# Kernel tuning notes

Hardware: AMD Instinct MI355X
Metric: run time of the kernel (lower is better)

## Reference

```python
"""Hybrid decoder block (Hymba-style parallel head groups): native sparse attention group + RWKV-7 time-mix group sharing one combined input projection and one output projection, followed by a gated ConvFFN.

Input  x: (BATCH, SEQ, D_MODEL) float32. Output: (BATCH, SEQ, D_MODEL).
"""
import math
import jax
import jax.numpy as jnp
from jax import lax
import numpy as np

D_MODEL = 1024
BATCH = 2
SEQ = 8192
DEPTH = 1

HEAD_DIM = 64
NSA_HEADS = 8
NSA_KV_GROUPS = 2
NSA_HPG = NSA_HEADS // NSA_KV_GROUPS
RWKV_HEADS = 8
D_NSA = NSA_HEADS * HEAD_DIM
D_RWKV = RWKV_HEADS * HEAD_DIM
D_MIX = D_NSA + D_RWKV
D_KV = NSA_KV_GROUPS * HEAD_DIM
CMP_BLOCK = 32
CMP_STRIDE = 16
CMP_HIDDEN = 128
SEL_BLOCK = 64
SEL_TOPN = 16
WINDOW = 512
Q_BLOCK = 128
N_BUCKETS = 32
MAX_DISTANCE = 128
LORA_W = 64
LORA_A = 64
LORA_G = 128
D_FF = 2816
CONV_W = 3
NORM_EPS = 1e-6
GN_EPS = 64e-5
NEG_INF = -1e30
FORCE_SCORE = 1e9
NSA_SPLITS = (D_NSA, D_KV, D_KV, D_KV, D_KV, D_KV, D_KV, 3 * NSA_HEADS)
RWKV_SPLITS = (D_RWKV, D_RWKV, D_RWKV, LORA_W, LORA_A, LORA_G)
D_NSA_IN = sum(NSA_SPLITS)
D_RWKV_IN = sum(RWKV_SPLITS)
D_IN = D_NSA_IN + D_RWKV_IN


def rmsnorm(x, g, eps=NORM_EPS):
    xf = x.astype(jnp.float32)
    y = xf * lax.rsqrt(jnp.mean(xf * xf, axis=-1, keepdims=True) + eps)
    return (y * g).astype(x.dtype)


def t5_bucket(dist):
    n = jnp.maximum(dist, 0)
    max_exact = N_BUCKETS // 2
    nf = jnp.maximum(n, 1).astype(jnp.float32)
    large = max_exact + (jnp.log(nf / max_exact) / math.log(MAX_DISTANCE / max_exact)
                         * (N_BUCKETS - max_exact)).astype(jnp.int32)
    large = jnp.minimum(large, N_BUCKETS - 1)
    return jnp.where(n < max_exact, n, large)


def token_shift(z):
    return jnp.pad(z, ((0, 0), (1, 0), (0, 0)))[:, :-1]


def causal_dwconv(z, w, b):
    T = z.shape[1]
    zp = jnp.pad(z, ((0, 0), (CONV_W - 1, 0), (0, 0)))
    return b + sum(zp[:, i:i + T] * w[i] for i in range(CONV_W))


def compress(kv, pos, w1, b1, w2, b2):
    B, T, G, dh = kv.shape
    nc = (T - CMP_BLOCK) // CMP_STRIDE + 1
    idx = jnp.arange(nc)[:, None] * CMP_STRIDE + jnp.arange(CMP_BLOCK)[None, :]
    blk = kv[:, idx] + pos[None, None, :, None, :]
    blk = blk.transpose(0, 1, 3, 2, 4).reshape(B, nc, G, CMP_BLOCK * dh)
    return jax.nn.gelu(blk @ w1 + b1) @ w2 + b2


def nsa_attention(q, k_cmp, v_cmp, k_sel, v_sel, k_win, v_win, gates, rel_bias):
    B, T = q.shape[0], q.shape[1]
    G, R, dh = NSA_KV_GROUPS, NSA_HPG, HEAD_DIM
    nc = k_cmp.shape[1]
    ns = T // SEL_BLOCK
    n_top = min(SEL_TOPN, ns)
    scale = dh ** -0.5
    bias_grq = rel_bias.reshape(N_BUCKETS, G, R)
    bias_gbr = bias_grq.transpose(1, 0, 2)
    cmp_start = jnp.arange(nc) * CMP_STRIDE
    cmp_end = cmp_start + CMP_BLOCK - 1
    sel_start = jnp.arange(ns) * SEL_BLOCK
    overlap = ((cmp_start[:, None] < sel_start[None, :] + SEL_BLOCK)
               & (cmp_end[:, None] >= sel_start[None, :])).astype(jnp.float32)
    ks_blk = k_sel.reshape(B, ns, SEL_BLOCK, G, dh).transpose(0, 3, 1, 2, 4)
    vs_blk = v_sel.reshape(B, ns, SEL_BLOCK, G, dh).transpose(0, 3, 1, 2, 4)
    kw_pad = jnp.pad(k_win, ((0, 0), (WINDOW, 0), (0, 0), (0, 0)))
    vw_pad = jnp.pad(v_win, ((0, 0), (WINDOW, 0), (0, 0), (0, 0)))
    b_ix = jnp.arange(B)[:, None, None, None]
    g_ix = jnp.arange(G)[None, :, None, None]
    blk_ix = jnp.arange(SEL_BLOCK)
    win_ix = jnp.arange(Q_BLOCK + WINDOW)
    sel_ix = jnp.arange(ns)[None, :]

    def query_block(qb):
        q0 = qb * Q_BLOCK
        t = q0 + jnp.arange(Q_BLOCK)
        qq = lax.dynamic_slice_in_dim(q, q0, Q_BLOCK, axis=1).reshape(B, Q_BLOCK, G, R, dh)
        gg = lax.dynamic_slice_in_dim(gates, q0, Q_BLOCK, axis=1).reshape(B, Q_BLOCK, G, R, 3)

        d_c = t[:, None] - cmp_end[None, :]
        m_c = d_c >= 0
        l_c = (jnp.einsum('bqgrd,bcgd->bgrqc', qq, k_cmp).astype(jnp.float32) * scale
               + bias_grq[t5_bucket(d_c)].transpose(2, 3, 0, 1))
        p_c = jax.nn.softmax(jnp.where(m_c, l_c, NEG_INF), axis=-1) * m_c
        o_c = jnp.einsum('bgrqc,bcgd->bqgrd', p_c.astype(v_cmp.dtype), v_cmp)

        imp = jnp.einsum('bgrqc,cn->bgqn', p_c, overlap)
        cur = (t // SEL_BLOCK)[:, None]
        forced = (sel_ix == 0) | (sel_ix == cur) | (sel_ix == cur - 1)
        score = jnp.where(sel_start[None, :] <= t[:, None],
                          jnp.where(forced, FORCE_SCORE, imp), NEG_INF)
        _, top_idx = lax.top_k(score, n_top)
        k_s = ks_blk[b_ix, g_ix, top_idx].reshape(B, G, Q_BLOCK, n_top * SEL_BLOCK, dh)
        v_s = vs_blk[b_ix, g_ix, top_idx].reshape(B, G, Q_BLOCK, n_top * SEL_BLOCK, dh)
        s_pos = (top_idx[..., None] * SEL_BLOCK + blk_ix).reshape(B, G, Q_BLOCK, n_top * SEL_BLOCK)
        d_s = t[None, None, :, None] - s_pos
        m_s = (d_s >= 0)[:, :, None]
        l_s = (jnp.einsum('bqgrd,bgqkd->bgrqk', qq, k_s).astype(jnp.float32) * scale
               + bias_gbr[g_ix, t5_bucket(d_s)].transpose(0, 1, 4, 2, 3))
        p_s = jax.nn.softmax(jnp.where(m_s, l_s, NEG_INF), axis=-1)
        o_s = jnp.einsum('bgrqk,bgqkd->bqgrd', p_s.astype(v_s.dtype), v_s)

        k_w = lax.dynamic_slice_in_dim(kw_pad, q0, Q_BLOCK + WINDOW, axis=1)
        v_w = lax.dynamic_slice_in_dim(vw_pad, q0, Q_BLOCK + WINDOW, axis=1)
        s_w = q0 - WINDOW + win_ix
        d_w = t[:, None] - s_w[None, :]
        m_w = (d_w >= 0) & (d_w < WINDOW) & (s_w[None, :] >= 0)
        l_w = (jnp.einsum('bqgrd,bkgd->bgrqk', qq, k_w).astype(jnp.float32) * scale
               + bias_grq[t5_bucket(d_w)].transpose(2, 3, 0, 1))
        p_w = jax.nn.softmax(jnp.where(m_w, l_w, NEG_INF), axis=-1)
        o_w = jnp.einsum('bgrqk,bkgd->bqgrd', p_w.astype(v_w.dtype), v_w)

        o = gg[..., 0:1] * o_c + gg[..., 1:2] * o_s + gg[..., 2:3] * o_w
        return o.reshape(B, Q_BLOCK, D_NSA)

    out = lax.map(query_block, jnp.arange(T // Q_BLOCK))
    return out.transpose(1, 0, 2, 3).reshape(B, T, D_NSA)


def _wkv7_step(state, inp):
    r, w, k, v, a, b = inp
    sa = jnp.einsum('bhvk,bhk->bhv', state, a)
    state = state * w[:, :, None, :] + sa[..., None] * b[:, :, None, :] + v[..., None] * k[:, :, None, :]
    return state, jnp.einsum('bhvk,bhk->bhv', state, r)


def rwkv7_time_mix(feats, w0, w2, a0, a2, g2, k_k, k_a, r_k, ln_w, ln_b):
    B, T, _ = feats.shape
    H, N = RWKV_HEADS, HEAD_DIM
    r, k, v, xw, xa, xg = jnp.split(feats, np.cumsum(RWKV_SPLITS)[:-1].tolist(), axis=-1)
    w = -jax.nn.softplus(-(w0 + jnp.tanh(xw) @ w2)) - 0.5
    decay = jnp.exp(-jnp.exp(w.astype(jnp.float32)))
    a = jax.nn.sigmoid(a0 + xa @ a2)
    g = jax.nn.sigmoid(xg) @ g2

    def heads(z):
        return z.reshape(B, T, H, N).astype(jnp.float32)

    kk = heads(k * k_k)
    kk = kk / jnp.maximum(jnp.sqrt(jnp.sum(kk * kk, axis=-1, keepdims=True)), 1e-12)
    k = k * (1.0 + (a - 1.0) * k_a)
    rh, kh, vh, ah = heads(r), heads(k), heads(v), heads(a)
    xs = tuple(z.transpose(1, 0, 2, 3) for z in (rh, heads(decay), kh, vh, -kk, kk * ah))
    state0 = jnp.zeros((B, H, N, N), jnp.float32)
    _, y = lax.scan(_wkv7_step, state0, xs)
    y = y.transpose(1, 0, 2, 3)
    mu = jnp.mean(y, axis=-1, keepdims=True)
    var = jnp.mean(jnp.square(y - mu), axis=-1, keepdims=True)
    y = ((y - mu) * lax.rsqrt(var + GN_EPS)).reshape(B, T, D_RWKV) * ln_w + ln_b
    bonus = jnp.sum(rh * kh * r_k, axis=-1, keepdims=True) * vh
    y = (y + bonus.reshape(B, T, D_RWKV)) * g
    return y.astype(feats.dtype)


def setup_inputs(seed: int = 0) -> dict:
    key = jax.random.key(seed)
    ks = list(jax.random.split(key, 32))
    L = DEPTH

    def nrm(shape, scale):
        return scale * jax.random.normal(ks.pop(), shape, jnp.float32)

    def unif(shape, lo, hi):
        return jax.random.uniform(ks.pop(), shape, jnp.float32, minval=lo, maxval=hi)

    return {
        'x': nrm((BATCH, SEQ, D_MODEL), 1.0),
        'norm1_g': 1.0 + nrm((L, D_MODEL), 0.02),
        'w_in': nrm((L, D_MODEL, D_IN), D_MODEL ** -0.5),
        'q_norm_g': 1.0 + nrm((L, HEAD_DIM), 0.02),
        'k_norm_g': 1.0 + nrm((L, 3, HEAD_DIM), 0.02),
        'cmp_pos': nrm((L, 2, CMP_BLOCK, HEAD_DIM), 0.02),
        'cmp_w1': nrm((L, 2, CMP_BLOCK * HEAD_DIM, CMP_HIDDEN), (CMP_BLOCK * HEAD_DIM) ** -0.5),
        'cmp_b1': nrm((L, 2, CMP_HIDDEN), 0.02),
        'cmp_w2': nrm((L, 2, CMP_HIDDEN, HEAD_DIM), CMP_HIDDEN ** -0.5),
        'cmp_b2': nrm((L, 2, HEAD_DIM), 0.02),
        'rel_bias': nrm((N_BUCKETS, NSA_HEADS), 0.5),
        'rwkv_mu': unif((L, D_RWKV_IN), 0.0, 1.0),
        'w0': unif((L, D_RWKV), -6.0, -1.0),
        'w2': nrm((L, LORA_W, D_RWKV), 0.1 * LORA_W ** -0.5),
        'a0': nrm((L, D_RWKV), 0.1),
        'a2': nrm((L, LORA_A, D_RWKV), 0.5 * LORA_A ** -0.5),
        'g2': nrm((L, LORA_G, D_RWKV), LORA_G ** -0.5),
        'k_k': 0.85 + nrm((L, D_RWKV), 0.02),
        'k_a': 1.0 + nrm((L, D_RWKV), 0.02),
        'r_k': nrm((L, RWKV_HEADS, HEAD_DIM), 0.1),
        'ln_x_w': 1.0 + nrm((L, D_RWKV), 0.02),
        'ln_x_b': nrm((L, D_RWKV), 0.02),
        'w_out': nrm((L, D_MIX, D_MODEL), D_MIX ** -0.5),
        'norm2_g': 1.0 + nrm((L, D_MODEL), 0.02),
        'ffn_up': nrm((L, D_MODEL, 2 * D_FF), D_MODEL ** -0.5),
        'conv_w': nrm((L, CONV_W, 2 * D_FF), CONV_W ** -0.5),
        'conv_b': nrm((L, 2 * D_FF), 0.02),
        'ffn_down': nrm((L, D_FF, D_MODEL), D_FF ** -0.5),
    }


def reference(x, norm1_g, w_in, q_norm_g, k_norm_g, cmp_pos, cmp_w1, cmp_b1, cmp_w2, cmp_b2,
              rel_bias, rwkv_mu, w0, w2, a0, a2, g2, k_k, k_a, r_k, ln_x_w, ln_x_b,
              w_out, norm2_g, ffn_up, conv_w, conv_b, ffn_down):
    B, T, _ = x.shape
    G, H, dh = NSA_KV_GROUPS, NSA_HEADS, HEAD_DIM
    nsa_cuts = np.cumsum(NSA_SPLITS)[:-1].tolist()

    def kv_heads(z):
        return z.reshape(B, T, G, dh)

    for l in range(DEPTH):
        h = rmsnorm(x, norm1_g[l])
        proj = h @ w_in[l]
        q, kc, vc, ksl, vsl, kwn, vwn, gl = jnp.split(proj[..., :D_NSA_IN], nsa_cuts, axis=-1)
        q = rmsnorm(q.reshape(B, T, H, dh), q_norm_g[l])
        k_cmp = rmsnorm(compress(kv_heads(kc), cmp_pos[l, 0], cmp_w1[l, 0], cmp_b1[l, 0],
                                 cmp_w2[l, 0], cmp_b2[l, 0]), k_norm_g[l, 0])
        v_cmp = compress(kv_heads(vc), cmp_pos[l, 1], cmp_w1[l, 1], cmp_b1[l, 1],
                         cmp_w2[l, 1], cmp_b2[l, 1])
        k_sel = rmsnorm(kv_heads(ksl), k_norm_g[l, 1])
        k_win = rmsnorm(kv_heads(kwn), k_norm_g[l, 2])
        gates = jax.nn.sigmoid(gl).reshape(B, T, H, 3)
        o_nsa = nsa_attention(q, k_cmp, v_cmp, k_sel, kv_heads(vsl), k_win, kv_heads(vwn),
                              gates, rel_bias)

        rw = proj[..., D_NSA_IN:]
        rw = rw + (token_shift(rw) - rw) * rwkv_mu[l]
        o_rwkv = rwkv7_time_mix(rw, w0[l], w2[l], a0[l], a2[l], g2[l], k_k[l], k_a[l],
                                r_k[l], ln_x_w[l], ln_x_b[l])
        x = x + jnp.concatenate([o_nsa, o_rwkv], axis=-1) @ w_out[l]

        h = rmsnorm(x, norm2_g[l])
        u = causal_dwconv(h @ ffn_up[l], conv_w[l], conv_b[l])
        u_val, u_gate = jnp.split(u, 2, axis=-1)
        x = x + (jax.nn.silu(u_gate) * u_val) @ ffn_down[l]
    return x
```

## Files before the change

kernel.hip:

```cpp
#include <hip/hip_runtime.h>
#include <hip/hip_cooperative_groups.h>
#include <cstdio>
#include <cstdint>
namespace cg = cooperative_groups;

#define MK_LAS __attribute__((address_space(3)))
constexpr int MK_TIDTAB = 147456 - 512;
__device__ __forceinline__ int mk_slot() { return (int)(__builtin_amdgcn_s_getreg((5 << 11) | 4) & 63u); }
__device__ __forceinline__ void mk_tid_init() { if ((threadIdx.x & 63u) == 0u) *(volatile MK_LAS int*)(MK_TIDTAB + 4 * mk_slot()) = (int)(threadIdx.x >> 6); }
__device__ __forceinline__ int mk_tid() { const int w = __builtin_amdgcn_readfirstlane(*(volatile MK_LAS int*)(MK_TIDTAB + 4 * mk_slot())); int l; asm volatile("v_mbcnt_lo_u32_b32 %0, -1, 0\n\tv_mbcnt_hi_u32_b32 %0, -1, %0" : "=v"(l)); return w * 64 + l; }
namespace pg8 {
#define PG8_LAS __attribute__((address_space(3)))
typedef unsigned short bf16_t;
typedef short bf16x8 __attribute__((ext_vector_type(8)));
typedef float f32x4 __attribute__((ext_vector_type(4)));
typedef unsigned u32x4 __attribute__((ext_vector_type(4)));
constexpr int BM = 256, BK = 64, HALF = 128, HTB = HALF * BK * 2  , STAGE_BYTES = 8 * HTB, NXCD = 8, WGM = 8;

__host__ __device__ __forceinline__ int lds_byte(int r, int c) { const int st = (r >> 4) * 2 + (c >> 5), rr = r & 15, cc = c & 31, ob = rr * 64 + cc * 2; return st * 1024 + (ob ^ (((ob >> 9) & 1) << 5)); }
__host__ __device__ __forceinline__ void stage_rc(int b, int& R, int& C) { const int st = b / 1024, sb = b % 1024, swz = sb ^ (((sb >> 9) & 1) << 5); R = (st >> 1) * 16 + swz / 64; C = (st & 1) * 32 + (swz % 64) / 2; }
__host__ __device__ __forceinline__ int perm32(int rho) { const int n = rho >> 4, i = rho & 15; return 8 * (i >> 2) + 4 * n + (i & 3); }

struct Unit { int pm, pn; };
struct Gemm { const bf16_t* A; const bf16_t* Bt; int M, N, K; };

struct StaticOrder {
    int nM, nN, nwg, G, c;
    __host__ __device__ void init(int M, int N, int G_, int c_) { nM = M / BM; nN = N / BM; nwg = nM * nN; G = G_; c = c_; }
    __host__ __device__ bool next(int i, Unit& u) const {
        const long L = (long)i * G + c; if (L >= nwg) return false;
        int wgid = (int)L; { const int q = nwg / NXCD, r = nwg % NXCD, xcd = wgid % NXCD, off = wgid / NXCD; wgid = (xcd < r ? xcd * (q + 1) : r * (q + 1) + (xcd - r) * q) + off; }
        const int nig = WGM * nN, gid = wgid / nig, fm = gid * WGM, gsz = (nM - fm) < WGM ? (nM - fm) : WGM;
        u.pm = fm + ((wgid % nig) % gsz); u.pn = (wgid % nig) / gsz; return true;
    }
    __device__ __forceinline__ void a_ready(const Unit&) const {}
    __device__ __forceinline__ void done(const Unit&) const {}
};

__device__ __forceinline__ unsigned cvt_pk_bf16(float lo, float hi) { unsigned r; asm volatile("v_cvt_pk_bf16_f32 %0, %1, %2" : "=v"(r) : "v"(lo), "v"(hi)); return r; }
typedef float f32x2 __attribute__((ext_vector_type(2)));
__device__ __forceinline__ f32x2 gelu_pk(f32x2 v) {
    const f32x2 av = __builtin_elementwise_abs(v), d = av * 0.2316418882f + 1.0f;
    f32x2 t; t.x = __builtin_amdgcn_rcpf(d.x); t.y = __builtin_amdgcn_rcpf(d.y);
    f32x2 q = t * 0.5307027145f + (-0.7265760135f); q = q * t + 0.7107068705f; q = q * t + (-0.142248368f); q = q * t + 0.127414796f; q = q * t;
    const f32x2 s = (v * v) * (-0.72134752044f);
    f32x2 e; e.x = __builtin_amdgcn_exp2f(s.x); e.y = __builtin_amdgcn_exp2f(s.y);
    const f32x2 m = v * (q * e), r = v - m;
    f32x2 o; o.x = v.x < 0.f ? m.x : r.x; o.y = v.y < 0.f ? m.y : r.y; return o;
}

template <int ACT  > struct EpiBf16 {
    static constexpr bool PERM = true, AFTER_DRAIN = false; static_assert(ACT == 0 || ACT == 1, "EpiBf16: ACT is 0 (none) or 1 (gelu_pk)");
    bf16_t* O; int ldc; const float* bias; int split_cols; size_t split_stride; float scale0;
    __device__ __forceinline__ void operator()(const f32x4 (&acc)[2][2][4][2], const Unit& u, int wr, int wc, int fr, int fq) const {
        const int row0 = u.pm * BM + wr * 64 + fr; int colt = u.pn * BM; bf16_t* base = O;
        float sc = 1.f; if (split_cols) { const int t = colt / split_cols; base += (size_t)t * split_stride; colt -= t * split_cols; if (t == 0) sc = scale0; }
        const int col0 = colt + wc * 32 + 8 * fq, bcol0 = u.pn * BM + wc * 32 + 8 * fq;
        f32x4 bv[2][2];
#pragma unroll
        for (int bj = 0; bj < 2; ++bj)
#pragma unroll
            for (int n = 0; n < 2; ++n) bv[bj][n] = bias ? *(const f32x4*)(bias + bcol0 + bj * HALF + 4 * n) : (f32x4){0.f, 0.f, 0.f, 0.f};
#pragma unroll
        for (int ai = 0; ai < 2; ++ai)
#pragma unroll
            for (int m = 0; m < 4; ++m) { bf16_t* rowp = base + (size_t)(row0 + ai * HALF + m * 16) * ldc + col0;
#pragma unroll
                for (int bj = 0; bj < 2; ++bj) { f32x4 v0 = acc[ai][bj][m][0] + bv[bj][0], v1 = acc[ai][bj][m][1] + bv[bj][1];
                    if (ACT == 1) { f32x2 a = gelu_pk((f32x2){v0[0], v0[1]}), b = gelu_pk((f32x2){v0[2], v0[3]}), c = gelu_pk((f32x2){v1[0], v1[1]}), d = gelu_pk((f32x2){v1[2], v1[3]});
                        v0 = (f32x4){a.x, a.y, b.x, b.y}; v1 = (f32x4){c.x, c.y, d.x, d.y}; }
                    v0 = v0 * sc; v1 = v1 * sc; u32x4 w; w.x = cvt_pk_bf16(v0[0], v0[1]); w.y = cvt_pk_bf16(v0[2], v0[3]); w.z = cvt_pk_bf16(v1[0], v1[1]); w.w = cvt_pk_bf16(v1[2], v1[3]);
                    *(u32x4*)(rowp + bj * HALF) = w; } }
    }
};
struct EpiResF32 {
    static constexpr bool PERM = false, AFTER_DRAIN = false;
    const float* base; float* out; int ldc;
    __device__ __forceinline__ void operator()(const f32x4 (&acc)[2][2][4][2], const Unit& u, int wr, int wc, int fr, int fq) const {
        const int row0 = u.pm * BM + wr * 64 + fr, col0 = u.pn * BM + wc * 32 + 4 * fq;
#pragma unroll
        for (int ai = 0; ai < 2; ++ai)
#pragma unroll
            for (int m = 0; m < 4; ++m) { const size_t off = (size_t)(row0 + ai * HALF + m * 16) * ldc + col0;
#pragma unroll
                for (int bj = 0; bj < 2; ++bj)
#pragma unroll
                    for (int n = 0; n < 2; ++n) { const f32x4 b = *(const f32x4*)(base + off + bj * HALF + n * 16); *(f32x4*)(out + off + bj * HALF + n * 16) = b + acc[ai][bj][m][n]; } }
    }
};
struct EpiConvGate {
    static constexpr bool PERM = true, AFTER_DRAIN = false;
    bf16_t* ACT2; const float* cw; const float* cb;
    __device__ __forceinline__ void operator()(f32x4 (&acc)[2][2][4][2], const Unit& u, int wr, int wc, int fr, int fq) const {
        const int b = u.pm / 33, it = u.pm % 33, tb = it * 252 - 2 + wr * 126 + fr * 8, j0 = 128 * u.pn + 32 * wc + 8 * fq;
        if (tb < 0) {
#pragma unroll
            for (int bj = 0; bj < 2; ++bj)
#pragma unroll
                for (int n = 0; n < 2; ++n) { acc[0][bj][0][n] = (f32x4){0.f, 0.f, 0.f, 0.f}; acc[0][bj][1][n] = (f32x4){0.f, 0.f, 0.f, 0.f}; } }
#pragma unroll
        for (int n = 0; n < 2; ++n) {
            const f32x4 bv = *(const f32x4*)(cb + j0 + 4 * n), bg = *(const f32x4*)(cb + 2816 + j0 + 4 * n);
            f32x4 wv[3], wg[3];
#pragma unroll
            for (int k = 0; k < 3; ++k) { wv[k] = *(const f32x4*)(cw + k * 5632 + j0 + 4 * n); wg[k] = *(const f32x4*)(cw + k * 5632 + 2816 + j0 + 4 * n); }
            f32x4 hv[2], hg[2];
#pragma unroll
            for (int e = 0; e < 4; ++e) {
                hv[0][e] = __int_as_float(__builtin_amdgcn_update_dpp(0, __float_as_int(acc[1][0][2][n][e]), 0x111, 0xf, 0xf, false));
                hv[1][e] = __int_as_float(__builtin_amdgcn_update_dpp(0, __float_as_int(acc[1][0][3][n][e]), 0x111, 0xf, 0xf, false));
                hg[0][e] = __int_as_float(__builtin_amdgcn_update_dpp(0, __float_as_int(acc[1][1][2][n][e]), 0x111, 0xf, 0xf, false));
                hg[1][e] = __int_as_float(__builtin_amdgcn_update_dpp(0, __float_as_int(acc[1][1][3][n][e]), 0x111, 0xf, 0xf, false)); }
#pragma unroll
            for (int o = 0; o < 8; ++o) {
                const int t = tb + o; const bool ok = (o >= 2 || fr > 0) && t >= 0 && t < 8192;
                const f32x4 v2 = (o >= 2) ? acc[(o - 2) >> 2][0][(o - 2) & 3][n] : hv[o & 1], v1 = (o >= 1) ? acc[(o - 1) >> 2][0][(o - 1) & 3][n] : hv[1], v0 = acc[o >> 2][0][o & 3][n];
                const f32x4 g2 = (o >= 2) ? acc[(o - 2) >> 2][1][(o - 2) & 3][n] : hg[o & 1], g1 = (o >= 1) ? acc[(o - 1) >> 2][1][(o - 1) & 3][n] : hg[1], g0 = acc[o >> 2][1][o & 3][n];
                const f32x4 uv = bv + wv[0] * v2 + wv[1] * v1 + wv[2] * v0, ug = bg + wg[0] * g2 + wg[1] * g1 + wg[2] * g0;
                float r[4];
#pragma unroll
                for (int e = 0; e < 4; ++e) r[e] = ug[e] * __builtin_amdgcn_rcpf(1.f + __expf(-ug[e])) * uv[e];
                unsigned long long w = (unsigned long long)cvt_pk_bf16(r[0], r[1]) | ((unsigned long long)cvt_pk_bf16(r[2], r[3]) << 32);
                if (ok) *(unsigned long long*)(ACT2 + ((size_t)b * 8192 + t) * 2816 + j0 + 4 * n) = w;
            }
        }
    }
};
struct EpiProj {
    static constexpr bool PERM = true, AFTER_DRAIN = false; static constexpr float QS = 0.125f * 1.4426950408889634f;
    bf16_t* Q; bf16_t* SLAB;   bf16_t* RW; float* GATES; const float* qg; const float* kg;
    __device__ __forceinline__ void operator()(const f32x4 (&acc)[2][2][4][2], const Unit& u, int wr, int wc, int fr, int fq) const {
        const int grp = 4 * u.pn + wc;
        if (grp >= 49) return;
        const int row0 = u.pm * BM + wr * 64 + fr, d0 = 8 * fq;
        int kind; const float* g = nullptr;
        if (grp < 8) { kind = 1; g = qg; } else if (grp < 20) { const int which = (grp - 8) >> 1; kind = (which == 2 || which == 4) ? 1 : 0; g = kg + (which == 2 ? 64 : 128); } else if (grp == 20) kind = 2; else kind = 0;
        float gv[16];
        if (kind == 1) {
#pragma unroll
            for (int i = 0; i < 8; ++i) { gv[i] = g[d0 + i]; gv[8 + i] = g[32 + d0 + i]; }
        }
#pragma unroll
        for (int ai = 0; ai < 2; ++ai)
#pragma unroll
            for (int m = 0; m < 4; ++m) {
                const int row = row0 + ai * HALF + m * 16;
                f32x4 v0 = acc[ai][0][m][0], v1 = acc[ai][0][m][1], v2 = acc[ai][1][m][0], v3 = acc[ai][1][m][1];
                if (kind == 2) {
                    if (fq < 3) { float* gp = GATES + (size_t)row * 32 + d0;
                        f32x4 a, b;
#pragma unroll
                        for (int i = 0; i < 4; ++i) { a[i] = 1.f / (1.f + __expf(-v0[i])); b[i] = 1.f / (1.f + __expf(-v1[i])); }
                        *(f32x4*)gp = a; *(f32x4*)(gp + 4) = b; }
                    continue;
                }
                if (kind == 1) {
                    float ss = 0.f;
#pragma unroll
                    for (int i = 0; i < 4; ++i) ss += v0[i] * v0[i] + v1[i] * v1[i] + v2[i] * v2[i] + v3[i] * v3[i];
                    ss += __shfl_xor(ss, 16); ss += __shfl_xor(ss, 32);
                    const float s = rsqrtf(ss * (1.f / 64.f) + 1e-6f);
#pragma unroll
                    for (int i = 0; i < 4; ++i) { v0[i] *= s * gv[i]; v1[i] *= s * gv[4 + i]; v2[i] *= s * gv[8 + i]; v3[i] *= s * gv[12 + i]; }
                    if (grp < 8) { v0 = v0 * QS; v1 = v1 * QS; v2 = v2 * QS; v3 = v3 * QS; }
                }
                bf16_t* p;
                if (grp < 8) p = Q + (size_t)row * 512 + grp * 64;
                else if (grp < 20) { const int sl = grp - 8; p = SLAB + ((size_t)(sl >> 1) * 4 + (size_t)((row >> 13) * 2 + (sl & 1))) * (8192 * 64) + (size_t)(row & 8191) * 64; }
                else p = RW + (size_t)row * 1792 + (grp - 21) * 64;
                u32x4 w0, w1; w0.x = cvt_pk_bf16(v0[0], v0[1]); w0.y = cvt_pk_bf16(v0[2], v0[3]); w0.z = cvt_pk_bf16(v1[0], v1[1]); w0.w = cvt_pk_bf16(v1[2], v1[3]);
                w1.x = cvt_pk_bf16(v2[0], v2[1]); w1.y = cvt_pk_bf16(v2[2], v2[3]); w1.z = cvt_pk_bf16(v3[0], v3[1]); w1.w = cvt_pk_bf16(v3[2], v3[3]);
                *(u32x4*)(p + d0) = w0; *(u32x4*)(p + 32 + d0) = w1;
            }
    }
};
template <class Epi, class Sched, bool ALIGN_EPI = false, bool SP2 = false, int ROWMAP = 0>
__device__ __forceinline__ void gemm_phase(PG8_LAS unsigned char* lds, const Gemm g, const Sched& S, const Epi& E) {
    const int tid = mk_tid(), wid = __builtin_amdgcn_readfirstlane(tid >> 6), lane = tid & 63, wr = wid >> 2, wc = wid & 3, fr = lane & 15, fq = lane >> 4;
    const int K = g.K, nt = K / BK;
    unsigned voffA[2], voffB[2];
#pragma unroll
    for (int i = 0; i < 2; ++i) { int R, C; stage_rc(tid * 16 + i * 8192, R, C); const int Rb = Epi::PERM ? ((R & ~31) + perm32(R & 31)) : R;
        const int Ra = ROWMAP ? ((R >> 6) * 126 + (R & 15) * 8 + ((R >> 4) & 3)) : R;
        voffA[i] = (unsigned)(Ra * K + C) * 2u; voffB[i] = (unsigned)(Rb * K + C) * 2u; }
    const size_t kstep = (size_t)(BK * 2);
    const size_t hstep = (size_t)HALF * K * 2;
    const size_t tstep = 2 * hstep;
    const size_t hstepA = ROWMAP ? (size_t)4 * K * 2 : hstep;
#define PG8_ABASE(pm) (ROWMAP ? ((long)(((pm) / 33) * 8192 + ((pm) % 33) * 252 - 2) * (long)K * 2) : (long)((size_t)(pm) * tstep))
    const unsigned ldsw = (unsigned)wid * 1024u;
    const int aoff = lds_byte(wr * 64 + fr, fq * 8), boff = lds_byte(wc * 32 + fr, fq * 8);
#define PG8_SA(b, h) (((b) * 2 + (h)) * HTB)
#define PG8_SB(b, h) ((4 + (b) * 2 + (h)) * HTB)
#define PG8_STAGE(bufoff, gbase, voff) do { _Pragma("unroll") for (int _i = 0; _i < 2; ++_i) \
        __builtin_amdgcn_global_load_lds((const unsigned*)((const char*)(gbase) + (voff)[_i]), (PG8_LAS unsigned*)(lds + (bufoff) + ldsw + _i * 8192), 16, 0, 0); } while (0)
#define PG8_LDA(dst, b, h) do { _Pragma("unroll") for (int m = 0; m < 4; ++m) _Pragma("unroll") for (int k = 0; k < 2; ++k) dst[m][k] = *(const PG8_LAS bf16x8*)(lds + PG8_SA(b, h) + aoff + m * 2048 + k * 1024); } while (0)
#define PG8_LDB(dst, b, h) do { _Pragma("unroll") for (int n = 0; n < 2; ++n) _Pragma("unroll") for (int k = 0; k < 2; ++k) dst[n][k] = *(const PG8_LAS bf16x8*)(lds + PG8_SB(b, h) + boff + n * 2048 + k * 1024); } while (0)
#define PG8_MMA(ai, bj, At, Bt) do { __builtin_amdgcn_s_setprio(1); _Pragma("unroll") for (int m = 0; m < 4; ++m) _Pragma("unroll") for (int n = 0; n < 2; ++n) _Pragma("unroll") for (int k = 0; k < 2; ++k) \
        acc[ai][bj][m][n] = __builtin_amdgcn_mfma_f32_16x16x32_bf16(Bt[n][k], At[m][k], acc[ai][bj][m][n], 0, 0, 0); __builtin_amdgcn_s_setprio(0); } while (0)
#define PG8_WAIT_V(n) asm volatile("s_waitcnt vmcnt(" #n ")" ::: "memory")
#define PG8_WAIT_L(n) asm volatile("s_waitcnt lgkmcnt(" #n ")" ::: "memory")
#define PG8_BAR __builtin_amdgcn_s_barrier()
#define PG8_SCHED __builtin_amdgcn_sched_barrier(0)
    Unit cur, nxt; int ui = 0;
    if (!S.next(0, cur)) return;
    f32x4 acc[2][2][4][2];
#pragma unroll
    for (int a = 0; a < 2; ++a)
#pragma unroll
        for (int b = 0; b < 2; ++b)
#pragma unroll
            for (int m = 0; m < 4; ++m)
#pragma unroll
                for (int n = 0; n < 2; ++n) acc[a][b][m][n] = (f32x4){0.f, 0.f, 0.f, 0.f};
    bf16x8 At[4][2], B0[2][2], B1[2][2];
    const char* cA = (const char*)g.A + PG8_ABASE(cur.pm); const char* cB = (const char*)g.Bt + (size_t)cur.pn * tstep;
    S.a_ready(cur);
    if constexpr (SP2) {
        PG8_STAGE(PG8_SB(0, 0), cB, voffB); PG8_STAGE(PG8_SB(0, 1), cB + hstep, voffB); PG8_STAGE(PG8_SA(0, 0), cA, voffA); PG8_STAGE(PG8_SA(0, 1), cA + hstepA, voffA);
        if (wr == 1) PG8_BAR;
        PG8_WAIT_V(2); PG8_BAR;
        PG8_STAGE(PG8_SB(1, 0), cB + kstep, voffB); PG8_STAGE(PG8_SA(1, 0), cA + kstep, voffA); PG8_STAGE(PG8_SB(1, 1), cB + hstep + kstep, voffB);
        PG8_WAIT_V(6); PG8_BAR;
    } else {
        PG8_STAGE(PG8_SB(0, 0), cB, voffB); PG8_STAGE(PG8_SA(0, 0), cA, voffA); PG8_STAGE(PG8_SB(0, 1), cB + hstep, voffB); PG8_STAGE(PG8_SA(0, 1), cA + hstepA, voffA);
        if (wr == 1) PG8_BAR;
        PG8_WAIT_V(4); PG8_BAR;
        PG8_STAGE(PG8_SB(1, 0), cB + kstep, voffB); PG8_STAGE(PG8_SA(1, 0), cA + kstep, voffA); PG8_STAGE(PG8_SB(1, 1), cB + hstep + kstep, voffB);
        PG8_WAIT_V(6); PG8_BAR;
    }
    for (;;) {
        const bool has_next = S.next(ui + 1, nxt);
        const char* nA = has_next ? (const char*)g.A + PG8_ABASE(nxt.pm) : cA; const char* nB = has_next ? (const char*)g.Bt + (size_t)nxt.pn * tstep : cB;
        for (int t = 0; t < nt; t += 2) {
            const bool last = (t == nt - 2);
            const char* a1 = cA + (size_t)(t + 1) * kstep;
            const char* a2 = last ? nA : cA + (size_t)(t + 2) * kstep; const char* b2 = last ? nB : cB + (size_t)(t + 2) * kstep;
            const char* a3 = a2 + kstep; const char* b3 = b2 + kstep;
            if (last && has_next) S.a_ready(nxt);
            if constexpr (SP2) {
            PG8_LDB(B0, 0, 0); PG8_LDB(B1, 0, 1); PG8_SCHED; PG8_LDA(At, 0, 0); PG8_STAGE(PG8_SA(1, 1), a1 + hstepA, voffA);
            PG8_WAIT_V(8); PG8_WAIT_L(0); PG8_BAR; PG8_MMA(0, 0, At, B0); PG8_MMA(0, 1, At, B1); PG8_BAR; PG8_SCHED;
            PG8_LDA(At, 0, 1); PG8_STAGE(PG8_SB(0, 0), b2, voffB); PG8_STAGE(PG8_SB(0, 1), b2 + hstep, voffB); PG8_STAGE(PG8_SA(0, 0), a2, voffA);
            PG8_WAIT_V(8); PG8_WAIT_L(0); PG8_BAR; PG8_MMA(1, 0, At, B0); PG8_MMA(1, 1, At, B1); PG8_BAR; PG8_SCHED;
            PG8_LDB(B0, 1, 0); PG8_LDB(B1, 1, 1); PG8_SCHED; PG8_LDA(At, 1, 0); PG8_STAGE(PG8_SA(0, 1), a2 + hstepA, voffA);
            PG8_WAIT_V(8); PG8_WAIT_L(0); PG8_BAR; PG8_MMA(0, 0, At, B0); PG8_MMA(0, 1, At, B1); PG8_BAR; PG8_SCHED;
            PG8_LDA(At, 1, 1); PG8_STAGE(PG8_SB(1, 0), b3, voffB); PG8_STAGE(PG8_SB(1, 1), b3 + hstep, voffB); PG8_STAGE(PG8_SA(1, 0), a3, voffA);
            PG8_WAIT_V(8); PG8_WAIT_L(0); PG8_BAR; PG8_MMA(1, 0, At, B0); PG8_MMA(1, 1, At, B1); PG8_BAR; PG8_SCHED;
            } else {
            PG8_LDB(B0, 0, 0); PG8_SCHED; PG8_LDA(At, 0, 0); PG8_STAGE(PG8_SA(1, 1), a1 + hstepA, voffA);
            PG8_WAIT_L(8); PG8_BAR; PG8_WAIT_L(0); PG8_MMA(0, 0, At, B0); PG8_BAR; PG8_SCHED;
            PG8_LDB(B1, 0, 1); PG8_STAGE(PG8_SB(0, 0), b2, voffB);
            PG8_BAR; PG8_WAIT_L(0); PG8_MMA(0, 1, At, B1); PG8_BAR;
            PG8_LDA(At, 0, 1); PG8_STAGE(PG8_SA(0, 0), a2, voffA);
            PG8_BAR; PG8_WAIT_L(0); PG8_MMA(1, 0, At, B0); PG8_BAR; PG8_SCHED;
            PG8_STAGE(PG8_SB(0, 1), b2 + hstep, voffB);
            PG8_WAIT_V(6); PG8_BAR; PG8_MMA(1, 1, At, B1); PG8_BAR;
            PG8_LDB(B0, 1, 0); PG8_SCHED; PG8_LDA(At, 1, 0); PG8_STAGE(PG8_SA(0, 1), a2 + hstepA, voffA);
            PG8_WAIT_L(8); PG8_BAR; PG8_WAIT_L(0); PG8_MMA(0, 0, At, B0); PG8_BAR; PG8_SCHED;
            PG8_LDB(B1, 1, 1); PG8_STAGE(PG8_SB(1, 0), b3, voffB);
            PG8_BAR; PG8_WAIT_L(0); PG8_MMA(0, 1, At, B1); PG8_BAR;
            PG8_LDA(At, 1, 1); PG8_STAGE(PG8_SA(1, 0), a3, voffA);
            PG8_BAR; PG8_WAIT_L(0); PG8_MMA(1, 0, At, B0); PG8_BAR; PG8_SCHED;
            PG8_STAGE(PG8_SB(1, 1), b3 + hstep, voffB);
            PG8_WAIT_V(6); PG8_BAR; PG8_MMA(1, 1, At, B1); PG8_BAR;
            }
        }
        if constexpr (ALIGN_EPI) { if (wr == 0) PG8_BAR; }
        if constexpr (!Epi::AFTER_DRAIN) { E(acc, cur, wr, wc, fr, fq); S.done(cur); }
        if (!has_next) break;
#pragma unroll
        for (int a = 0; a < 2; ++a)
#pragma unroll
            for (int b = 0; b < 2; ++b)
#pragma unroll
                for (int m = 0; m < 4; ++m)
#pragma unroll
                    for (int n = 0; n < 2; ++n) acc[a][b][m][n] = (f32x4){0.f, 0.f, 0.f, 0.f};
        cur = nxt; cA = nA; cB = nB; ++ui;
        if constexpr (ALIGN_EPI) { if (wr == 1) PG8_BAR; }
    }
    PG8_WAIT_V(0);
    if constexpr (!ALIGN_EPI) { if (wr == 0) PG8_BAR; }
    PG8_BAR;
    if constexpr (Epi::AFTER_DRAIN) { E.fused(acc, cur, wr, wc, fr, fq, lds, wid, lane); S.done(cur); }
#undef PG8_ABASE
#undef PG8_SA
#undef PG8_SB
#undef PG8_STAGE
#undef PG8_LDA
#undef PG8_LDB
#undef PG8_MMA
#undef PG8_WAIT_V
#undef PG8_WAIT_L
#undef PG8_BAR
#undef PG8_SCHED
}
}

namespace nsa {
#define NLAS __attribute__((address_space(3)))
typedef short bf16x8 __attribute__((ext_vector_type(8)));
typedef short s16x4 __attribute__((ext_vector_type(4)));
typedef float f32x16 __attribute__((ext_vector_type(16)));
typedef unsigned u32x4 __attribute__((ext_vector_type(4)));
typedef short v4i16_t __attribute__((ext_vector_type(4)));
typedef unsigned short bf16;
typedef float f32x2_t __attribute__((ext_vector_type(2))); typedef __bf16 bf16x2_t __attribute__((ext_vector_type(2)));

constexpr float LOG2E = 1.4426950408889634f;
constexpr float QSCALE = 0.125f * LOG2E;
constexpr float NEGBIG = -1e30f;
constexpr int L_K = 0, L_V = 16384, L_IMP = 32768, L_SELM = 65536, L_TAB = 66560, L_WSF = 69120, L_OST = 71168, L_BYTES = 136704;
constexpr int TOPN = 16;

struct Tensors { const bf16* Q; const bf16* KS; const bf16* VS; const bf16* KW; const bf16* VW; const bf16* KC; const bf16* VC; const float* gates; const float* rel_bias; bf16* MIX; };

__device__ __forceinline__ int crow(int r, int hi) { return (r & 3) + 8 * (r >> 2) + 4 * hi; }
__device__ __forceinline__ int t5bucket(int n) {
  if (n < 16) return n < 0 ? 0 : n;
  if (n >= 128) return 31;
  int v = 16 + (int)(logf((float)n / 16.f) / 2.0794415416798357f * 16.f);
  return v > 31 ? 31 : v;
}
__device__ __forceinline__ unsigned cvtpk(float lo, float hi) { f32x2_t v = {lo, hi}; bf16x2_t b = __builtin_convertvector(v, bf16x2_t); return __builtin_bit_cast(unsigned, b); }
__device__ __forceinline__ void dma16(const void* g, NLAS unsigned char* l) { __builtin_amdgcn_global_load_lds((const unsigned*)g, (NLAS unsigned*)l, 16, 0, 0); }
__device__ __forceinline__ s16x4 vtr(const NLAS unsigned char* p) { return __builtin_bit_cast(s16x4, __builtin_amdgcn_ds_read_tr16_b64_v4i16((NLAS v4i16_t*)p)); }
__device__ __forceinline__ void lds_add(NLAS unsigned* p, unsigned v) { (void)__hip_atomic_fetch_add(p, v, __ATOMIC_RELAXED, __HIP_MEMORY_SCOPE_WORKGROUP); }
#define NSA_WAITBAR() asm volatile("s_waitcnt vmcnt(0) lgkmcnt(0)\n\ts_barrier" ::: "memory")

__device__ __forceinline__ void issue_tile(NLAS unsigned char* lds, int slot, const bf16* Kb, const bf16* Vb, int row0, int wid, int lane, bool withV) {
  dma16(Kb + (size_t)(row0 + lane) * 64 + wid * 8, lds + L_K + slot * 8192 + wid * 1024);
  if (withV) dma16(Vb + (size_t)(row0 + 16 * (wid & 3) + (lane >> 2)) * 64 + (wid >> 2) * 32 + (lane & 3) * 8, lds + L_V + slot * 8192 + wid * 1024);
}

template <int PASS>
__device__ __forceinline__ void tile_compute(NLAS unsigned char* lds, int slot, const bf16x8 (&qr)[4], f32x16& o0, f32x16& o1, float& mhat, float& lsum,
                                             float cbase, bool lanesel, bool near, int dq, int step, int dmax, const NLAS float* tabr,
                                             float invl, NLAS unsigned* impq, int nbase, NLAS float* wsf, int lane) {
  const int r32 = lane & 31, hi = lane >> 5;
  const float cinit = lanesel ? (cbase - mhat) : NEGBIG;
  f32x16 p0, p1;
#pragma unroll
  for (int r = 0; r < 16; ++r) { p0[r] = cinit; p1[r] = cinit; }
  {
    const NLAS unsigned char* kb = lds + L_K + slot * 8192 + hi * 1024 + r32 * 16;
#pragma unroll
    for (int d0 = 0; d0 < 4; ++d0) {
      const bf16x8 b0 = *(const NLAS bf16x8*)(kb + d0 * 2048), b1 = *(const NLAS bf16x8*)(kb + d0 * 2048 + 512);
      p0 = __builtin_amdgcn_mfma_f32_32x32x16_bf16(b0, qr[d0], p0, 0, 0, 0);
      p1 = __builtin_amdgcn_mfma_f32_32x32x16_bf16(b1, qr[d0], p1, 0, 0, 0);
    }
  }
  if (near) {
#pragma unroll
    for (int r = 0; r < 16; ++r) {
      const int kk = crow(r, hi);
      { const int d = dq - step * kk; const bool vis = (d >= 0) && (d < dmax); const int idx = d < 0 ? 0 : (d > 128 ? 128 : d); const float v = p0[r] + tabr[idx]; p0[r] = vis ? v : NEGBIG; }
      { const int d = dq - step * (kk + 32); const bool vis = (d >= 0) && (d < dmax); const int idx = d < 0 ? 0 : (d > 128 ? 128 : d); const float v = p1[r] + tabr[idx]; p1[r] = vis ? v : NEGBIG; }
    }
  }
  if (PASS != 2) {
    float a = fmaxf(fmaxf(p0[0], p0[1]), p1[0]), b = fmaxf(fmaxf(p0[2], p0[3]), p1[1]); a = fmaxf(fmaxf(a, p1[2]), p1[3]);
#pragma unroll
    for (int r = 4; r < 16; r += 4) { a = fmaxf(fmaxf(a, p0[r]), p0[r + 1]); b = fmaxf(fmaxf(b, p0[r + 2]), p0[r + 3]); a = fmaxf(fmaxf(a, p1[r]), p1[r + 1]); b = fmaxf(fmaxf(b, p1[r + 2]), p1[r + 3]); }
    float rm = fmaxf(a, b);
    { auto rr = __builtin_amdgcn_permlane32_swap(__float_as_uint(rm), __float_as_uint(rm), false, false); rm = fmaxf(__uint_as_float(rr[0]), __uint_as_float(rr[1])); }
    if (__any(rm > 8.f)) {
      const float dl = fmaxf(rm, 0.f); mhat += dl;
#pragma unroll
      for (int r = 0; r < 16; ++r) { p0[r] -= dl; p1[r] -= dl; }
      const float f = __builtin_amdgcn_exp2f(-dl); lsum *= f;
      if (PASS == 0) {
        if (hi == 0) wsf[r32] = f;
        asm volatile("s_waitcnt lgkmcnt(0)" ::: "memory");
#pragma unroll
        for (int r = 0; r < 16; ++r) { const float fr = wsf[crow(r, hi)]; o0[r] *= fr; o1[r] *= fr; }
        asm volatile("s_waitcnt lgkmcnt(0)" ::: "memory");
      }
    }
  }
#pragma unroll
  for (int r = 0; r < 16; ++r) { p0[r] = __builtin_amdgcn_exp2f(p0[r]); p1[r] = __builtin_amdgcn_exp2f(p1[r]); }
  if (PASS == 2) {
#pragma unroll
    for (int r = 0; r < 16; ++r) { p0[r] *= invl; p1[r] *= invl; }
    if (impq) {
#pragma unroll
      for (int a = 0; a < 4; ++a) {
        { const int n = nbase + 2 * a + hi; const float gs = (p0[4 * a] + p0[4 * a + 1]) + (p0[4 * a + 2] + p0[4 * a + 3]);
          lds_add(impq + n, (unsigned)(gs * 1048576.f + 0.5f)); if (n + 1 < 128) lds_add(impq + n + 1, (unsigned)(p0[4 * a + 3] * 1048576.f + 0.5f)); }
        { const int n = nbase + 8 + 2 * a + hi; const float gs = (p1[4 * a] + p1[4 * a + 1]) + (p1[4 * a + 2] + p1[4 * a + 3]);
          lds_add(impq + n, (unsigned)(gs * 1048576.f + 0.5f)); if (n + 1 < 128) lds_add(impq + n + 1, (unsigned)(p1[4 * a + 3] * 1048576.f + 0.5f)); }
      }
    }
  } else {
    float s = 0.f;
#pragma unroll
    for (int r = 0; r < 16; ++r) s += p0[r] + p1[r];
    lsum += s;
  }
  if (PASS != 1) {
    u32x4 pw[4];
#pragma unroll
    for (int k = 0; k < 4; ++k) { pw[0][k] = cvtpk(p0[2 * k], p0[2 * k + 1]); pw[1][k] = cvtpk(p0[8 + 2 * k], p0[8 + 2 * k + 1]); pw[2][k] = cvtpk(p1[2 * k], p1[2 * k + 1]); pw[3][k] = cvtpk(p1[8 + 2 * k], p1[8 + 2 * k + 1]); }
    const NLAS unsigned char* vp = lds + L_V + slot * 8192 + ((lane >> 4) & 1) * 32 + (lane & 3) * 8 + (4 * hi + ((lane & 15) >> 2)) * 64;
#pragma unroll
    for (int ks = 0; ks < 4; ++ks) {
      const bf16x8 pa = __builtin_bit_cast(bf16x8, pw[ks]);
      { const s16x4 lo = vtr(vp + ks * 1024), hh = vtr(vp + ks * 1024 + 512); const bf16x8 vf = {lo[0], lo[1], lo[2], lo[3], hh[0], hh[1], hh[2], hh[3]};
        o0 = __builtin_amdgcn_mfma_f32_32x32x16_bf16(pa, vf, o0, 0, 0, 0); }
      { const s16x4 lo = vtr(vp + 4096 + ks * 1024), hh = vtr(vp + 4096 + ks * 1024 + 512); const bf16x8 vf = {lo[0], lo[1], lo[2], lo[3], hh[0], hh[1], hh[2], hh[3]};
        o1 = __builtin_amdgcn_mfma_f32_32x32x16_bf16(pa, vf, o1, 0, 0, 0); }
    }
  }
}

template <bool FIRST>
__device__ __forceinline__ void add_scaled(NLAS float* stg, const f32x16& o0, const f32x16& o1, float fac, NLAS float* wsf, int lane) {
  const int r32 = lane & 31, hi = lane >> 5;
  if (hi == 0) wsf[r32] = fac;
  asm volatile("s_waitcnt lgkmcnt(0)" ::: "memory");
#pragma unroll
  for (int r = 0; r < 16; ++r) { const int orow = crow(r, hi); const float f = wsf[orow];
    if (FIRST) { stg[orow * 64 + r32] = o0[r] * f; stg[orow * 64 + 32 + r32] = o1[r] * f; }
    else { stg[orow * 64 + r32] += o0[r] * f; stg[orow * 64 + 32 + r32] += o1[r] * f; } }
  asm volatile("s_waitcnt lgkmcnt(0)" ::: "memory");
}
__device__ __forceinline__ float merge_halves_sum(float v) { auto rr = __builtin_amdgcn_permlane32_swap(__float_as_uint(v), __float_as_uint(v), false, false); return __uint_as_float(rr[0]) + __uint_as_float(rr[1]); }

__device__ __forceinline__ void unit(const Tensors& T, int b, int g, int qb, NLAS unsigned char* lds) {
  int tid_ = mk_tid(); asm volatile("" : "+v"(tid_));
  const int tid = tid_, lane = tid & 63, wid = __builtin_amdgcn_readfirstlane(tid >> 6), r32 = lane & 31, hi = lane >> 5;
  const int hr = wid >> 1, qh = wid & 1, h = 4 * g + hr, slab = b * 2 + g, t0 = 64 * qb, qq = 32 * qh + r32, t = t0 + qq;
  const size_t tok = (size_t)b * 8192 + t;
  NLAS unsigned* imp = (NLAS unsigned*)(lds + L_IMP); NLAS unsigned* selm = (NLAS unsigned*)(lds + L_SELM); NLAS float* tab = (NLAS float*)(lds + L_TAB);
  NLAS float* wsf = (NLAS float*)(lds + L_WSF) + wid * 64; const NLAS float* tabr = tab + hr * 132;
  const bool dotopk = qb >= TOPN;
  for (int i = tid; i < 4 * 129; i += 512) { const int rr = i / 129, d = i % 129; tab[rr * 132 + d] = T.rel_bias[t5bucket(d) * 8 + 4 * g + rr] * LOG2E; }
  if (dotopk) for (int i = tid; i < 64 * 128; i += 512) imp[i] = 0u;
  bf16x8 qr[4];
#pragma unroll
  for (int d0 = 0; d0 < 4; ++d0) qr[d0] = *(const bf16x8*)(T.Q + tok * 512 + h * 64 + d0 * 16 + hi * 8);
  const float* gp = T.gates + tok * 32 + h * 3; const float g_c = gp[0], g_s = gp[1], g_w = gp[2];
  NLAS float* stg = (NLAS float*)(lds + L_OST) + wid * 2048;
  const bf16* KC = T.KC + (size_t)slab * 512 * 64; const bf16* VC = T.VC + (size_t)slab * 512 * 64;
  const bf16* KS = T.KS + (size_t)slab * 8192 * 64; const bf16* VS = T.VS + (size_t)slab * 8192 * 64;
  const bf16* KW = T.KW + (size_t)slab * 8192 * 64; const bf16* VW = T.VW + (size_t)slab * 8192 * 64;
  issue_tile(lds, 0, KC, VC, 0, wid, lane, false);
  NSA_WAITBAR();
  const float b31 = tabr[128];
  const int nct = ((4 * qb + 2) >> 6) + 1;
  float mhat = 0.f, lsum = 0.f; f32x16 o0, o1;
#pragma unroll
  for (int r = 0; r < 16; ++r) { o0[r] = 0.f; o1[r] = 0.f; }
  for (int ct = 0; ct < nct; ++ct) {
    if (ct + 1 < nct) issue_tile(lds, (ct + 1) & 1, KC, VC, 64 * (ct + 1), wid, lane, false);
    const bool near = ct + 2 >= nct;
    tile_compute<1>(lds, ct & 1, qr, o0, o1, mhat, lsum, near ? 0.f : b31, true, near, t - 31 - 1024 * ct, 16, 1 << 30, tabr, 0.f, nullptr, 0, wsf, lane);
    NSA_WAITBAR();
  }
  lsum = merge_halves_sum(lsum);
  const float invl_c = lsum > 0.f ? 1.f / lsum : 0.f;
  issue_tile(lds, 0, KC, VC, 0, wid, lane, true);
  NSA_WAITBAR();
  for (int ct = 0; ct < nct; ++ct) {
    if (ct + 1 < nct) issue_tile(lds, (ct + 1) & 1, KC, VC, 64 * (ct + 1), wid, lane, true);
    const bool near = ct + 2 >= nct;
    tile_compute<2>(lds, ct & 1, qr, o0, o1, mhat, lsum, near ? 0.f : b31, true, near, t - 31 - 1024 * ct, 16, 1 << 30, tabr, invl_c, dotopk ? imp + qq * 128 : nullptr, 16 * ct, wsf, lane);
    NSA_WAITBAR();
  }
  add_scaled<true>(stg, o0, o1, g_c, wsf, lane);
  {
    const int q = tid >> 3, part = tid & 7; unsigned bits = 0u;
    if (dotopk) {
      unsigned key[16];
#pragma unroll
      for (int i = 0; i < 16; ++i) { const int n = 16 * part + i; const unsigned v = imp[q * 128 + n]; key[i] = (n >= 1 && n <= qb - 2) ? ((v << 7) | (unsigned)(127 - n)) : 0u; }
      unsigned thr = 0u;
      for (int bit = 31; bit >= 0; --bit) { const unsigned cand = thr | (1u << bit); int cnt = 0;
#pragma unroll
        for (int i = 0; i < 16; ++i) cnt += (key[i] >= cand) ? 1 : 0;
        cnt += __shfl_xor(cnt, 1); cnt += __shfl_xor(cnt, 2); cnt += __shfl_xor(cnt, 4);
        if (cnt >= TOPN - 3) thr = cand; }
#pragma unroll
      for (int i = 0; i < 16; ++i) { const int n = 16 * part + i; if ((key[i] >= thr && key[i] != 0u) || n == 0 || n == qb || n == qb - 1) bits |= 1u << i; }
    } else {
#pragma unroll
      for (int i = 0; i < 16; ++i) if (16 * part + i <= qb) bits |= 1u << i;
    }
    ((NLAS unsigned short*)selm)[q * 8 + part] = (unsigned short)bits;
  }
  issue_tile(lds, 0, KS, VS, 0, wid, lane, true);
  NSA_WAITBAR();
  const unsigned long long mlo = (unsigned long long)selm[qq * 4 + 0] | ((unsigned long long)selm[qq * 4 + 1] << 32), mhi = (unsigned long long)selm[qq * 4 + 2] | ((unsigned long long)selm[qq * 4 + 3] << 32);
  mhat = 0.f; lsum = 0.f;
#pragma unroll
  for (int r = 0; r < 16; ++r) { o0[r] = 0.f; o1[r] = 0.f; }
  for (int j = 0; j <= qb; ++j) {
    if (j < qb) issue_tile(lds, (j + 1) & 1, KS, VS, 64 * (j + 1), wid, lane, true);
    const bool near = j + 2 >= qb; const bool sel = (((j < 64 ? mlo : mhi) >> (j & 63)) & 1ull) != 0ull;
    tile_compute<0>(lds, j & 1, qr, o0, o1, mhat, lsum, near ? 0.f : b31, sel, near, t - 64 * j, 1, 1 << 30, tabr, 0.f, nullptr, 0, wsf, lane);
    NSA_WAITBAR();
  }
  lsum = merge_halves_sum(lsum);
  add_scaled<false>(stg, o0, o1, lsum > 0.f ? g_s / lsum : 0.f, wsf, lane);
  const int jw0 = qb >= 8 ? qb - 8 : 0;
  issue_tile(lds, jw0 & 1, KW, VW, 64 * jw0, wid, lane, true);
  NSA_WAITBAR();
  mhat = 0.f; lsum = 0.f;
#pragma unroll
  for (int r = 0; r < 16; ++r) { o0[r] = 0.f; o1[r] = 0.f; }
  for (int j = jw0; j <= qb; ++j) {
    if (j < qb) issue_tile(lds, (j + 1) & 1, KW, VW, 64 * (j + 1), wid, lane, true);
    const bool near = (j + 2 >= qb) || (j + 8 == qb);
    tile_compute<0>(lds, j & 1, qr, o0, o1, mhat, lsum, near ? 0.f : b31, true, near, t - 64 * j, 1, 512, tabr, 0.f, nullptr, 0, wsf, lane);
    NSA_WAITBAR();
  }
  lsum = merge_halves_sum(lsum);
  add_scaled<false>(stg, o0, o1, lsum > 0.f ? g_w / lsum : 0.f, wsf, lane);
  {
    bf16* Ow = T.MIX + ((size_t)b * 8192 + t0 + 32 * qh) * 1024 + h * 64;
#pragma unroll
    for (int i = 0; i < 4; ++i) { const int row = i * 8 + (lane >> 3), ch = lane & 7; const NLAS float* sp = stg + row * 64 + ch * 8;
      u32x4 v; v.x = cvtpk(sp[0], sp[1]); v.y = cvtpk(sp[2], sp[3]); v.z = cvtpk(sp[4], sp[5]); v.w = cvtpk(sp[6], sp[7]); *(u32x4*)(Ow + (size_t)row * 1024 + ch * 8) = v; }
  }
  NSA_WAITBAR();
}
}
namespace rwkv {
#define RLAS __attribute__((address_space(3)))
typedef unsigned short bf16;
typedef short bf16x8 __attribute__((ext_vector_type(8)));
typedef short bf16x4 __attribute__((ext_vector_type(4)));
typedef float f32x4 __attribute__((ext_vector_type(4)));
typedef unsigned u32x2 __attribute__((ext_vector_type(2)));
typedef unsigned u32x4 __attribute__((ext_vector_type(4)));
typedef float f32x2_t __attribute__((ext_vector_type(2))); typedef __bf16 bf16x2_t __attribute__((ext_vector_type(2)));
constexpr int LD = 72, MATB = 64 * LD * 2;
constexpr int M_AT = 0, M_ATT = MATB, M_BT = 2 * MATB, M_BTT = 3 * MATB, M_KT = 4 * MATB, M_KTT = 5 * MATB, M_RT = 6 * MATB, M_VT = 7 * MATB;
constexpr int A_AB = 8 * MATB, A_AK = 9 * MATB, A_RB = 10 * MATB, A_RK = 11 * MATB, L_DIAG = 12 * MATB, L_TII = L_DIAG + 4096, L_E = L_TII + 2048, L_SEG = L_E + 16384, L_PC = L_SEG + 2048, L_BYTES = L_PC + 256;
struct Tensors {
  const bf16* RW; const bf16* LORA;
  const float *mu, *w0, *a0, *k_k, *k_a, *r_k, *ln_w, *ln_b;
  bf16 *G, *HADD, *RWM, *Y0, *HT; float* PC; float* BON; bf16* VM;
  bf16* MIX;
};
__device__ __forceinline__ int opq(int x) { asm volatile("" : "+s"(x)); return x; }
__device__ __forceinline__ float bf2f(bf16 v) { return __uint_as_float((unsigned)v << 16); }
__device__ __forceinline__ unsigned cvtpk(float lo, float hi) { f32x2_t v = {lo, hi}; bf16x2_t b = __builtin_convertvector(v, bf16x2_t); return __builtin_bit_cast(unsigned, b); }
__device__ __forceinline__ bf16x4 pack4(const f32x4& v) { u32x2 r; r.x = cvtpk(v[0], v[1]); r.y = cvtpk(v[2], v[3]); return __builtin_bit_cast(bf16x4, r); }
__device__ __forceinline__ f32x4 mfma16(bf16x4 a, bf16x4 b, f32x4 c) { return __builtin_amdgcn_mfma_f32_16x16x16bf16_1k(a, b, c, 0, 0, 0); }
__device__ __forceinline__ f32x4 mfma32(bf16x8 a, bf16x8 b, f32x4 c) { return __builtin_amdgcn_mfma_f32_16x16x32_bf16(a, b, c, 0, 0, 0); }
__device__ __forceinline__ float sigm(float x) { return __builtin_amdgcn_rcpf(1.f + __expf(-x)); }
__device__ __forceinline__ void unpack8(const u32x4& w, float (&o)[8]) {
  o[0] = __uint_as_float(w.x << 16); o[1] = __uint_as_float(w.x & 0xffff0000u); o[2] = __uint_as_float(w.y << 16); o[3] = __uint_as_float(w.y & 0xffff0000u);
  o[4] = __uint_as_float(w.z << 16); o[5] = __uint_as_float(w.z & 0xffff0000u); o[6] = __uint_as_float(w.w << 16); o[7] = __uint_as_float(w.w & 0xffff0000u);
}
__device__ __forceinline__ void ld8(const float* p, float (&o)[8]) { const f32x4 a = *(const f32x4*)p, b = *(const f32x4*)(p + 4); o[0] = a[0]; o[1] = a[1]; o[2] = a[2]; o[3] = a[3]; o[4] = b[0]; o[5] = b[1]; o[6] = b[2]; o[7] = b[3]; }
struct Prep8 { float r[8], kp[8], v[8], e[8], a[8], kk[8]; };
__device__ __forceinline__ void prep8(const Tensors& T, size_t m, int t, int h, int c0, Prep8& o) {
  const bf16* rw = T.RW + m * 1792 + h * 64 + c0; const bf16* lo = T.LORA + m * 1536 + h * 64 + c0; const int c = h * 64 + c0;
  float rc[8], kc[8], vc[8], rp[8], kp[8], vp[8], al[8], wl[8], mr[8], mk[8], mv[8], a0v[8], w0v[8], kkv[8], kav[8];
  unpack8(*(const u32x4*)rw, rc); unpack8(*(const u32x4*)(rw + 512), kc); unpack8(*(const u32x4*)(rw + 1024), vc);
  if (t > 0) { unpack8(*(const u32x4*)(rw - 1792), rp); unpack8(*(const u32x4*)(rw + 512 - 1792), kp); unpack8(*(const u32x4*)(rw + 1024 - 1792), vp); }
  else {
#pragma unroll
    for (int j = 0; j < 8; ++j) { rp[j] = 0.f; kp[j] = 0.f; vp[j] = 0.f; } }
  unpack8(*(const u32x4*)(lo + 512), al); unpack8(*(const u32x4*)lo, wl);
  ld8(T.mu + c, mr); ld8(T.mu + 512 + c, mk); ld8(T.mu + 1024 + c, mv); ld8(T.a0 + c, a0v); ld8(T.w0 + c, w0v); ld8(T.k_k + c, kkv); ld8(T.k_a + c, kav);
#pragma unroll
  for (int j = 0; j < 8; ++j) {
    const float rm = rc[j] + (rp[j] - rc[j]) * mr[j], km = kc[j] + (kp[j] - kc[j]) * mk[j], vm = vc[j] + (vp[j] - vc[j]) * mv[j];
    const float a = sigm(a0v[j] + al[j]);
    o.r[j] = rm; o.v[j] = vm; o.a[j] = a; o.kk[j] = km * kkv[j]; o.kp[j] = km * (1.f + (a - 1.f) * kav[j]);
    const float wr = w0v[j] + wl[j]; const float sp = (-wr > 20.f) ? -wr : __logf(1.f + __expf(-wr)); o.e[j] = __expf(-sp - 0.5f);
  }
}

__device__ __forceinline__ void p1_item(const Tensors& T, int bh, int ch, RLAS unsigned char* lds) {
  int tid_ = mk_tid(); asm volatile("" : "+v"(tid_));
  const int tid = tid_, lane = tid & 63, wid = __builtin_amdgcn_readfirstlane(tid >> 6), col = lane & 15, q = lane >> 4;
  const int b = bh >> 3, h = bh & 7; const size_t item = (size_t)bh * 128 + ch;
  const int MVT = opq(M_VT);
  RLAS float* E = (RLAS float*)(lds + L_E); RLAS float* SEG = (RLAS float*)(lds + L_SEG); RLAS float* PCL = (RLAS float*)(lds + L_PC);
  const int i = tid >> 3, c0 = (tid & 7) * 8; const int t = ch * 64 + i; const size_t m = (size_t)b * 8192 + t;
  Prep8 P; prep8(T, m, t, h, c0, P);
  float ss = 0.f, bo = 0.f;
  { float rk[8]; ld8(T.r_k + h * 64 + c0, rk);
#pragma unroll
    for (int j = 0; j < 8; ++j) { ss += P.kk[j] * P.kk[j]; bo += P.r[j] * P.kp[j] * rk[j]; } }
  ss += __shfl_xor(ss, 1); ss += __shfl_xor(ss, 2); ss += __shfl_xor(ss, 4);
  bo += __shfl_xor(bo, 1); bo += __shfl_xor(bo, 2); bo += __shfl_xor(bo, 4);
  if ((tid & 7) == 0) T.BON[item * 64 + i] = bo;
  { u32x4 w; w.x = cvtpk(P.v[0], P.v[1]); w.y = cvtpk(P.v[2], P.v[3]); w.z = cvtpk(P.v[4], P.v[5]); w.w = cvtpk(P.v[6], P.v[7]); *(u32x4*)(T.VM + item * 4096 + i * 64 + c0) = w; }
  const float kinv = 1.f / fmaxf(sqrtf(ss), 1e-12f);
#pragma unroll
  for (int j = 0; j < 8; ++j) E[i * 64 + c0 + j] = P.e[j];
  __syncthreads();
  { const int k = tid & 63, sg = tid >> 6; float run = 0.f;
#pragma unroll
    for (int ii = 0; ii < 8; ++ii) { run += E[(sg * 8 + ii) * 64 + k]; E[(sg * 8 + ii) * 64 + k] = run; }
    SEG[sg * 64 + k] = run; }
  __syncthreads();
  { const int k = tid & 63, sg = wid; float off = 0.f;
    for (int s2 = 0; s2 < sg; ++s2) off += SEG[s2 * 64 + k];
#pragma unroll
    for (int ii = 0; ii < 8; ++ii) E[(sg * 8 + ii) * 64 + k] += off; }
  __syncthreads();
  {
    float av[8], bv[8], kv[8], rv[8];
#pragma unroll
    for (int j = 0; j < 8; ++j) {
      const float cum = E[i * 64 + c0 + j];
      const float pinc = __expf(-cum), pexc = __expf(-(cum - P.e[j])), pinv = __expf(cum);
      const float kk = P.kk[j] * kinv;
      av[j] = -kk * pexc; bv[j] = kk * P.a[j] * pinv; kv[j] = P.kp[j] * pinv; rv[j] = P.r[j] * pinc;
      if (i == 63) { PCL[c0 + j] = pinc; T.PC[item * 64 + c0 + j] = pinc; }
    }
    u32x4 w;
    w.x = cvtpk(av[0], av[1]); w.y = cvtpk(av[2], av[3]); w.z = cvtpk(av[4], av[5]); w.w = cvtpk(av[6], av[7]); *(RLAS u32x4*)(lds + M_AT + (i * LD + c0) * 2) = w;
    w.x = cvtpk(bv[0], bv[1]); w.y = cvtpk(bv[2], bv[3]); w.z = cvtpk(bv[4], bv[5]); w.w = cvtpk(bv[6], bv[7]); *(RLAS u32x4*)(lds + M_BT + (i * LD + c0) * 2) = w;
    w.x = cvtpk(kv[0], kv[1]); w.y = cvtpk(kv[2], kv[3]); w.z = cvtpk(kv[4], kv[5]); w.w = cvtpk(kv[6], kv[7]); *(RLAS u32x4*)(lds + M_KT + (i * LD + c0) * 2) = w;
    w.x = cvtpk(rv[0], rv[1]); w.y = cvtpk(rv[2], rv[3]); w.z = cvtpk(rv[4], rv[5]); w.w = cvtpk(rv[6], rv[7]); *(RLAS u32x4*)(lds + M_RT + (i * LD + c0) * 2) = w;
#pragma unroll
    for (int j = 0; j < 8; ++j) {
      *(RLAS bf16*)(lds + M_ATT + ((c0 + j) * LD + i) * 2) = (bf16)(cvtpk(av[j], 0.f) & 0xffffu);
      *(RLAS bf16*)(lds + M_BTT + ((c0 + j) * LD + i) * 2) = (bf16)(cvtpk(bv[j], 0.f) & 0xffffu);
      *(RLAS bf16*)(lds + M_KTT + ((c0 + j) * LD + i) * 2) = (bf16)(cvtpk(kv[j], 0.f) & 0xffffu);
      *(RLAS bf16*)(lds + MVT + ((c0 + j) * LD + i) * 2) = (bf16)(cvtpk(P.v[j], 0.f) & 0xffffu);
    }
  }
  __syncthreads();
  {
    const int it = wid & 3, src = wid >> 2;
    const RLAS unsigned char* SRC = lds + (src ? M_RT : M_AT) + ((16 * it + col) * LD + 8 * q) * 2;
    const bf16x8 b0 = *(const RLAS bf16x8*)SRC, b1 = *(const RLAS bf16x8*)(SRC + 64);
    const int gi = 16 * it + col;
#pragma unroll
    for (int jt = 0; jt < 4; ++jt)
#pragma unroll
      for (int which = 0; which < 2; ++which) {
        const RLAS unsigned char* AM = lds + (which ? M_KT : M_BT) + ((16 * jt + col) * LD + 8 * q) * 2;
        f32x4 acc = {0.f, 0.f, 0.f, 0.f};
        acc = mfma32(*(const RLAS bf16x8*)AM, b0, acc); acc = mfma32(*(const RLAS bf16x8*)(AM + 64), b1, acc);
#pragma unroll
        for (int r = 0; r < 4; ++r) { const int gj = 16 * jt + 4 * q + r; const bool keep = src ? (gj <= gi) : (gj < gi); acc[r] = keep ? acc[r] : 0.f; }
        const int dst = src ? (which ? A_RK : A_RB) : (which ? A_AK : A_AB);
        *(RLAS bf16x4*)(lds + dst + (gi * LD + 16 * jt + 4 * q) * 2) = pack4(acc);
        if (src == 0 && which == 0 && jt == it) {
#pragma unroll
          for (int r = 0; r < 4; ++r) *(RLAS float*)(lds + L_DIAG + ((it * 16 + col) * 16 + 4 * q + r) * 4) = acc[r];
        }
      }
  }
  __syncthreads();
  if (wid == 0) {
    const int blk = lane >> 4, c = lane & 15; const RLAS float* L = (const RLAS float*)(lds + L_DIAG) + blk * 256;
    float x[16];
#pragma unroll
    for (int ii = 0; ii < 16; ++ii) { float s = (ii == c) ? 1.f : 0.f;
#pragma unroll
      for (int mm = 0; mm < ii; ++mm) s += L[ii * 16 + mm] * x[mm];
      x[ii] = s; }
#pragma unroll
    for (int ii = 0; ii < 16; ++ii) *(RLAS bf16*)(lds + L_TII + ((blk * 16 + ii) * 16 + c) * 2) = (bf16)(cvtpk(x[ii], 0.f) & 0xffffu);
  }
  __syncthreads();
  {
    const bool isU = wid >= 4; const int ct = wid & 3;
    bf16x4 Xb[4];
#pragma unroll
    for (int ib = 0; ib < 4; ++ib) {
      f32x4 tmp;
      if (!isU) { const bf16x4 a4 = *(const RLAS bf16x4*)(lds + M_ATT + ((16 * ct + col) * LD + 16 * ib + 4 * q) * 2);
#pragma unroll
        for (int r = 0; r < 4; ++r) tmp[r] = bf2f((bf16)a4[r]); }
      else { tmp = (f32x4){0.f, 0.f, 0.f, 0.f};
#pragma unroll
        for (int ks = 0; ks < 2; ++ks) tmp = mfma32(*(const RLAS bf16x8*)(lds + A_AK + ((16 * ib + col) * LD + 32 * ks + 8 * q) * 2), *(const RLAS bf16x8*)(lds + MVT + ((16 * ct + col) * LD + 32 * ks + 8 * q) * 2), tmp); }
      const f32x4 zero = {0.f, 0.f, 0.f, 0.f};
      f32x4 t16 = zero;
#pragma unroll
      for (int mb = 0; mb < 4; ++mb) if (mb < ib) t16 = mfma16(*(const RLAS bf16x4*)(lds + A_AB + ((16 * ib + col) * LD + 16 * mb + 4 * q) * 2), Xb[mb], t16);
      tmp = tmp + t16;
      const f32x4 X = mfma16(*(const RLAS bf16x4*)(lds + L_TII + ((ib * 16 + col) * 16 + 4 * q) * 2), pack4(tmp), zero);
      Xb[ib] = pack4(X);
    }
    if (!isU) {
#pragma unroll
      for (int ib = 0; ib < 4; ++ib) { const int gi = 16 * ib + col;
        const bf16x4 r4 = *(const RLAS bf16x4*)(lds + M_RT + (gi * LD + 16 * ct + 4 * q) * 2); f32x4 acc;
#pragma unroll
        for (int r = 0; r < 4; ++r) acc[r] = bf2f((bf16)r4[r]);
#pragma unroll
        for (int mb = 0; mb < 4; ++mb) if (mb <= ib) acc = mfma16(Xb[mb], *(const RLAS bf16x4*)(lds + A_RB + (gi * LD + 16 * mb + 4 * q) * 2), acc);
        *(bf16x4*)(T.RWM + item * 4096 + gi * 64 + 16 * ct + 4 * q) = pack4(acc); }
#pragma unroll
      for (int kb = 0; kb < 4; ++kb) { const int gk = 16 * kb + col; f32x4 acc = {0.f, 0.f, 0.f, 0.f};
#pragma unroll
        for (int mb = 0; mb < 4; ++mb) acc = mfma16(Xb[mb], *(const RLAS bf16x4*)(lds + M_BTT + (gk * LD + 16 * mb + 4 * q) * 2), acc);
        const float pc = PCL[gk];
#pragma unroll
        for (int r = 0; r < 4; ++r) acc[r] *= pc;
        *(bf16x4*)(T.G + item * 4096 + gk * 64 + 16 * ct + 4 * q) = pack4(acc); }
    } else {
#pragma unroll
      for (int ib = 0; ib < 4; ++ib) { const int gi = 16 * ib + col; f32x4 acc = {0.f, 0.f, 0.f, 0.f}, acc2 = {0.f, 0.f, 0.f, 0.f};
#pragma unroll
        for (int mb = 0; mb < 4; ++mb) if (mb <= ib) acc = mfma16(Xb[mb], *(const RLAS bf16x4*)(lds + A_RB + (gi * LD + 16 * mb + 4 * q) * 2), acc);
#pragma unroll
        for (int ks = 0; ks < 2; ++ks) acc2 = mfma32(*(const RLAS bf16x8*)(lds + MVT + ((16 * ct + col) * LD + 32 * ks + 8 * q) * 2), *(const RLAS bf16x8*)(lds + A_RK + (gi * LD + 32 * ks + 8 * q) * 2), acc2);
        acc = acc + acc2;
        *(bf16x4*)(T.Y0 + item * 4096 + gi * 64 + 16 * ct + 4 * q) = pack4(acc); }
#pragma unroll
      for (int kb = 0; kb < 4; ++kb) { f32x4 acc = {0.f, 0.f, 0.f, 0.f}, acc2 = {0.f, 0.f, 0.f, 0.f};
#pragma unroll
        for (int mb = 0; mb < 4; ++mb) acc = mfma16(*(const RLAS bf16x4*)(lds + M_BTT + ((16 * kb + col) * LD + 16 * mb + 4 * q) * 2), Xb[mb], acc);
#pragma unroll
        for (int ks = 0; ks < 2; ++ks) acc2 = mfma32(*(const RLAS bf16x8*)(lds + M_KTT + ((16 * kb + col) * LD + 32 * ks + 8 * q) * 2), *(const RLAS bf16x8*)(lds + MVT + ((16 * ct + col) * LD + 32 * ks + 8 * q) * 2), acc2);
        const f32x4 pc = *(const RLAS f32x4*)(PCL + 16 * kb + 4 * q);
        acc = (acc + acc2) * pc;
        *(bf16x4*)(T.HADD + item * 4096 + (16 * ct + col) * 64 + 16 * kb + 4 * q) = pack4(acc); }
    }
  }
  __syncthreads();
}

__device__ __forceinline__ void scan_head(const Tensors& T, int bh, int wv, int lane) {
  const int col = lane & 15, q = lane >> 4, v = 16 * wv + col;
  f32x4 acc[4];
#pragma unroll
  for (int kb = 0; kb < 4; ++kb) acc[kb] = (f32x4){0.f, 0.f, 0.f, 0.f};
  for (int ch = 0; ch < 128; ++ch) {
    const size_t item = (size_t)bh * 128 + ch;
    const bf16* Gp = T.G + item * 4096; const bf16* Hp = T.HADD + item * 4096 + v * 64; const float* Pp = T.PC + item * 64;
    bf16x4 ga[4][4]; bf16x4 ha[4]; f32x4 pc[4];
#pragma unroll
    for (int kb = 0; kb < 4; ++kb) { ha[kb] = *(const bf16x4*)(Hp + 16 * kb + 4 * q); pc[kb] = *(const f32x4*)(Pp + 16 * kb + 4 * q);
#pragma unroll
      for (int mb = 0; mb < 4; ++mb) ga[kb][mb] = *(const bf16x4*)(Gp + (16 * kb + col) * 64 + 16 * mb + 4 * q); }
    bf16x4 hb[4];
#pragma unroll
    for (int kb = 0; kb < 4; ++kb) { hb[kb] = pack4(acc[kb]); *(bf16x4*)(T.HT + item * 4096 + v * 64 + 16 * kb + 4 * q) = hb[kb]; }
    f32x4 nw[4];
#pragma unroll
    for (int kb = 0; kb < 4; ++kb) {
#pragma unroll
      for (int r = 0; r < 4; ++r) nw[kb][r] = pc[kb][r] * acc[kb][r] + bf2f((bf16)ha[kb][r]);
#pragma unroll
      for (int mb = 0; mb < 4; ++mb) nw[kb] = mfma16(ga[kb][mb], hb[mb], nw[kb]);
    }
#pragma unroll
    for (int kb = 0; kb < 4; ++kb) acc[kb] = nw[kb];
  }
}

__device__ __forceinline__ void p2_item(const Tensors& T, int bh, int ch, int ib, int lane) {
  const int col = lane & 15, q = lane >> 4, b = bh >> 3, h = bh & 7; const size_t item = (size_t)bh * 128 + ch;
  const int i = 16 * ib + col, t = ch * 64 + i; const size_t m = (size_t)b * 8192 + t;
  const bf16* RWp = T.RWM + item * 4096 + i * 64 + 8 * q; const bf16* HTp = T.HT + item * 4096 + col * 64 + 8 * q;
  const bf16x8 rb0 = *(const bf16x8*)RWp, rb1 = *(const bf16x8*)(RWp + 32);
  f32x4 y[4];
#pragma unroll
  for (int vt = 0; vt < 4; ++vt) { const bf16x4 y0 = *(const bf16x4*)(T.Y0 + item * 4096 + i * 64 + 16 * vt + 4 * q);
#pragma unroll
    for (int r = 0; r < 4; ++r) y[vt][r] = bf2f((bf16)y0[r]);
    y[vt] = mfma32(*(const bf16x8*)(HTp + vt * 16 * 64), rb0, y[vt]); y[vt] = mfma32(*(const bf16x8*)(HTp + vt * 16 * 64 + 32), rb1, y[vt]); }
  const float bo = T.BON[item * 64 + i]; float vmix[4][4];
#pragma unroll
  for (int vt = 0; vt < 4; ++vt) { const bf16x4 v4 = *(const bf16x4*)(T.VM + item * 4096 + i * 64 + 16 * vt + 4 * q);
#pragma unroll
    for (int r = 0; r < 4; ++r) vmix[vt][r] = bf2f((bf16)v4[r]); }
  float s = 0.f;
#pragma unroll
  for (int vt = 0; vt < 4; ++vt) s += (y[vt][0] + y[vt][1]) + (y[vt][2] + y[vt][3]);
  s += __shfl_xor(s, 16); s += __shfl_xor(s, 32);
  const float mean = s * (1.f / 64.f); float qq = 0.f;
#pragma unroll
  for (int vt = 0; vt < 4; ++vt)
#pragma unroll
    for (int r = 0; r < 4; ++r) { const float d = y[vt][r] - mean; qq += d * d; }
  qq += __shfl_xor(qq, 16); qq += __shfl_xor(qq, 32);
  const float rstd = rsqrtf(qq * (1.f / 64.f) + 64e-5f);
#pragma unroll
  for (int vt = 0; vt < 4; ++vt) { const int c = h * 64 + 16 * vt + 4 * q;
    const f32x4 lw = *(const f32x4*)(T.ln_w + c), lb = *(const f32x4*)(T.ln_b + c); const bf16x4 g4 = *(const bf16x4*)(T.LORA + m * 1536 + 1024 + c);
    f32x4 o;
#pragma unroll
    for (int r = 0; r < 4; ++r) o[r] = ((y[vt][r] - mean) * rstd * lw[r] + lb[r] + bo * vmix[vt][r]) * bf2f((bf16)g4[r]);
    *(bf16x4*)(T.MIX + m * 1024 + 512 + c) = pack4(o); }
}
}
namespace {
#define LAS __attribute__((address_space(3)))
typedef unsigned short bf16;
typedef unsigned v4u __attribute__((ext_vector_type(4)));
typedef float f32x4 __attribute__((ext_vector_type(4)));
typedef short bf16x8 __attribute__((ext_vector_type(8)));
constexpr int NWAVES = 8, NTHREADS = 512;
constexpr int B_ = 2, T_ = 8192, D_ = 1024, M_ = B_ * T_, DIN = 3096, DFF = 2816, NPROJ = 3328, NLORA = 1536, KLORA = 256, NUPH = 2816;
constexpr size_t MiB = 1u << 20;
constexpr size_t WS_CTL = 0, WS_WIN = 1 * MiB, WS_WOUT = 8 * MiB, WS_WUP = 10 * MiB, WS_WDN = 21 * MiB, WS_LORAW = 27 * MiB, WS_B1P = 28 * MiB, WS_CW1T = 29 * MiB;
constexpr size_t WS_XN = 32 * MiB;
constexpr size_t WS_HT = 32 * MiB, WS_VM = 48 * MiB, WS_PC = 210 * MiB, WS_BON = 211 * MiB;
constexpr size_t WS_Q = 64 * MiB;
constexpr size_t WS_SLAB = 80 * MiB;
constexpr size_t WS_GATES = 104 * MiB;
constexpr size_t WS_RW = 106 * MiB;
constexpr size_t WS_LORA = 162 * MiB;
constexpr size_t WS_ACT = 210 * MiB;
constexpr size_t WS_CMP = 218 * MiB;
constexpr size_t WS_MIX = 220 * MiB;
constexpr size_t WS_U = 64 * MiB;
constexpr size_t WS_ACT2 = 64 * MiB;
constexpr size_t WS_END = 256 * MiB;
constexpr int LDS_BYTES = 147456;

__device__ __forceinline__ float bf2f(bf16 v) { return __uint_as_float((unsigned)v << 16); }
__device__ __forceinline__ unsigned f2bf(float f) { unsigned u = __float_as_uint(f); return (u + 0x7fffu + ((u >> 16) & 1u)) >> 16; }
__device__ __forceinline__ unsigned pk2(float lo, float hi) { return f2bf(lo) | (f2bf(hi) << 16); }
__device__ __forceinline__ float wsum(float v) {
#pragma unroll
  for (int o = 32; o >= 1; o >>= 1) v += __shfl_xor(v, o);
  return v;
}
__device__ __forceinline__ float wmax(float v) {
#pragma unroll
  for (int o = 32; o >= 1; o >>= 1) v = fmaxf(v, __shfl_xor(v, o));
  return v;
}
__device__ __forceinline__ int t5b(int n) {
  if (n < 16) return n < 0 ? 0 : n;
  if (n >= 128) return 31;
  int v = 16 + (int)(logf((float)n / 16.f) / 2.0794415416798357f * 16.f);
  return v > 31 ? 31 : v;
}
__device__ __forceinline__ float sigm(float x) { return 1.f / (1.f + expf(-x)); }
__device__ __forceinline__ float gelu_tanh(float x) { return 0.5f * x * (1.f + tanhf(0.7978845608028654f * (x + 0.044715f * x * x * x))); }

#define XB_TMO      128
#define XB_XCNT(j)  (256  + 64 * (j))
#define XB_XSUB(j)  (1280 + 64 * (j))
#define XB_XGEN(j)  (2304 + 64 * (j))
#define XB_TOP      3328
#define XB_TOPGEN   3392
#define XCD_BAR_WORDS 3456
#define XB_SPIN_CAP (1u << 18)

__device__ __forceinline__ unsigned xb_ld(unsigned* p)              { return __hip_atomic_load(p, __ATOMIC_RELAXED, __HIP_MEMORY_SCOPE_AGENT); }
__device__ __forceinline__ unsigned xb_add(unsigned* p, unsigned v) { return __hip_atomic_fetch_add(p, v, __ATOMIC_RELAXED, __HIP_MEMORY_SCOPE_AGENT); }
__device__ __forceinline__ unsigned xb_xcc_id() { return (unsigned)__builtin_amdgcn_s_getreg((3 << 11) | 20) & 0xFu; }
#define XB_SPIN(cond, bar) do { unsigned _sp = 0; while (cond) { __builtin_amdgcn_s_sleep(1); \
    if ((++_sp & 255u) == 0u) { if (xb_ld(&(bar)[XB_TMO])) break; if (_sp > XB_SPIN_CAP) { atomicAdd(&(bar)[XB_TMO], 1u); break; } } } } while (0)

struct XcdBarrier {
    unsigned* bar; unsigned x;
    volatile LAS unsigned* st;
};

__device__ __forceinline__ XcdBarrier xcd_barrier_post(unsigned* bar, volatile LAS unsigned* st) {
    XcdBarrier b; b.bar = bar; b.x = xb_xcc_id(); b.st = st;
    if (mk_tid() == 0) (void)xb_add(&bar[XB_XCNT(b.x)], 1u);
    return b;
}
__device__ __forceinline__ void xcd_barrier_complete(unsigned* bar, unsigned x, unsigned& nloc, unsigned& nx) {
    const unsigned G = gridDim.x * gridDim.y * gridDim.z;
    unsigned sum, cnt, mine, sp = 0u;
    for (;;) {
        sum = 0u; cnt = 0u; mine = 0u;
#pragma unroll
        for (unsigned j = 0; j < 16; ++j) { const unsigned c = xb_ld(&bar[XB_XCNT(j)]); sum += c; cnt += (c > 0u) ? 1u : 0u; mine = (j == x) ? c : mine; }
        if (sum == G) break;
        __builtin_amdgcn_s_sleep(1);
        if ((++sp & 255u) == 0u) { if (xb_ld(&bar[XB_TMO])) break; if (sp > XB_SPIN_CAP) { atomicAdd(&bar[XB_TMO], 1u); break; } }
    }
    nloc = mine > 0u ? mine : 1u; nx = cnt > 0u ? cnt : 1u;
}

__device__ __forceinline__ void xcd_barrier(const XcdBarrier& b) {
    asm volatile("s_waitcnt vmcnt(0)" ::: "memory");
    __syncthreads();
    if (mk_tid() == 0) {
        unsigned* bar = b.bar;
        __builtin_amdgcn_s_waitcnt(0);
        unsigned nloc = b.st[0], nx = b.st[1];
        if (nloc == 0u) { xcd_barrier_complete(bar, b.x, nloc, nx); b.st[0] = nloc; b.st[1] = nx; }
        const unsigned old = xb_add(&bar[XB_XSUB(b.x)], 1u);
        const unsigned gen = old / nloc;
        if (old + 1u == (gen + 1u) * nloc) {
            __builtin_amdgcn_fence(__ATOMIC_RELEASE, "agent");
            asm volatile("s_waitcnt vmcnt(0)" ::: "memory");
            const unsigned og = xb_add(&bar[XB_TOP], 1u);
            const unsigned tg = og / nx;
            if (og + 1u == (tg + 1u) * nx) xb_add(&bar[XB_TOPGEN], 1u);
            else XB_SPIN(xb_ld(&bar[XB_TOPGEN]) == tg, bar);
            __builtin_amdgcn_fence(__ATOMIC_ACQUIRE, "agent");
            xb_add(&bar[XB_XGEN(b.x)], 1u);
            asm volatile("s_waitcnt vmcnt(0)" ::: "memory");
        } else {
            XB_SPIN(xb_ld(&bar[XB_XGEN(b.x)]) == gen, bar);
            __builtin_amdgcn_fence(__ATOMIC_ACQUIRE, "agent");
            asm volatile("s_waitcnt vmcnt(0)" ::: "memory");
        }
    }
    __syncthreads();
}

struct Params {
  const float* in[28]; float* out; unsigned char* ws; int ph_lo, ph_hi, li, pad;
};

__device__ __forceinline__ void tr_item(const float* W, int ldn, int k0, int nsrc0, int nvalid, bf16* WT, int K, int dstrow0, LAS float* scr, int lane) {
#pragma unroll 8
  for (int i = 0; i < 32; ++i) { const int kk = 2 * i + (lane >> 5), c = lane & 31; scr[kk * 33 + c] = (c < nvalid) ? W[(size_t)(k0 + kk) * ldn + nsrc0 + c] : 0.f; }
  asm volatile("s_waitcnt lgkmcnt(0)" ::: "memory");
  const int c = lane & 7;
#pragma unroll
  for (int j = 0; j < 4; ++j) { const int n = (lane >> 3) + 8 * j; const LAS float* s = scr + (8 * c) * 33 + n;
    v4u o; o.x = pk2(s[0 * 33], s[1 * 33]); o.y = pk2(s[2 * 33], s[3 * 33]); o.z = pk2(s[4 * 33], s[5 * 33]); o.w = pk2(s[6 * 33], s[7 * 33]);
    *(v4u*)(WT + (size_t)(dstrow0 + n) * K + k0 + 8 * c) = o; }
  asm volatile("s_waitcnt lgkmcnt(0)" ::: "memory");
}
__device__ __forceinline__ void proj_src(int c, int& src, int& nv) {
  const int pn = c >> 8, bj = (c >> 7) & 1, wc = (c >> 5) & 3, grp = 4 * pn + wc, dim0 = 32 * bj;
  if (grp < 20) { src = grp * 64 + dim0; nv = 32; } else if (grp == 20) { src = 1280 + dim0; nv = bj == 0 ? 24 : 0; } else if (grp < 49) { src = 1304 + (grp - 21) * 64 + dim0; nv = 32; } else { src = 0; nv = 0; }
}
__device__ __forceinline__ void rms_row_to_bf16(const float* xrow, const float* g, bf16* orow, int lane) {
  const f32x4* xr = (const f32x4*)xrow + lane; const f32x4* gr = (const f32x4*)g + lane;
  f32x4 v[4]; float s = 0.f;
#pragma unroll
  for (int j = 0; j < 4; ++j) { v[j] = xr[64 * j]; s += (v[j].x * v[j].x + v[j].y * v[j].y) + (v[j].z * v[j].z + v[j].w * v[j].w); }
  const float r = rsqrtf(wsum(s) * (1.f / D_) + 1e-6f);
  unsigned long long* o8 = (unsigned long long*)orow + lane;
#pragma unroll
  for (int j = 0; j < 4; ++j) { const f32x4 gg = gr[64 * j]; o8[64 * j] = (unsigned long long)pk2(v[j].x * r * gg.x, v[j].y * r * gg.y) | ((unsigned long long)pk2(v[j].z * r * gg.z, v[j].w * r * gg.w) << 32); }
}

__device__ __forceinline__ void phase_prologue(const Params& p, LAS unsigned char* lds, int wave, int lane) {
  LAS float* scr = (LAS float*)(lds + wave * 16384);
  const int gw = blockIdx.x * NWAVES + wave, NGW = gridDim.x * NWAVES;
  const float* w_in = p.in[2]; const float* w_out = p.in[22]; const float* ffn_up = p.in[24]; const float* ffn_down = p.in[27];
  bf16* WIN = (bf16*)(p.ws + WS_WIN); bf16* WOUT = (bf16*)(p.ws + WS_WOUT); bf16* WUP = (bf16*)(p.ws + WS_WUP); bf16* WDN = (bf16*)(p.ws + WS_WDN);
  constexpr int I_IN = 16 * (NPROJ / 32), I_OUT = 16 * 32, I_UP = 16 * (2 * DFF / 32), I_DN = 44 * 32, I_CW = 2 * 32 * 4, NITEMS = I_IN + I_OUT + I_UP + I_DN + I_CW;
  for (int it = gw; it < NITEMS; it += NGW) {
    int r = it;
    if (r < I_IN) { const int nr = NPROJ / 32, kb = r / nr, run = r % nr; int src, nv; proj_src(32 * run, src, nv); tr_item(w_in, DIN, 64 * kb, src, nv, WIN, D_, 32 * run, scr, lane); continue; } r -= I_IN;
    if (r < I_OUT) { const int kb = r / 32, run = r % 32; tr_item(w_out, D_, 64 * kb, 32 * run, 32, WOUT, D_, 32 * run, scr, lane); continue; } r -= I_OUT;
    if (r < I_UP) { const int nr = 2 * DFF / 32, kb = r / nr, run = r % nr; const int c = 32 * run; const int src = ((c >> 7) & 1) * DFF + 128 * (c >> 8) + (c & 127);
      tr_item(ffn_up, 2 * DFF, 64 * kb, src, 32, WUP, D_, c, scr, lane); continue; } r -= I_UP;
    if (r < I_DN) { const int kb = r / 32, run = r % 32; tr_item(ffn_down, D_, 64 * kb, 32 * run, 32, WDN, DFF, 32 * run, scr, lane); continue; } r -= I_DN;
    { const int kv = r >> 7, kb = (r >> 2) & 31, run = r & 3; tr_item(p.in[6] + (size_t)kv * 2048 * 128, 128, 64 * kb, 32 * run, 32, (bf16*)(p.ws + WS_CW1T) + (size_t)kv * 128 * 2048, 2048, 32 * run, scr, lane); }
  }
  { bf16* LW = (bf16*)(p.ws + WS_LORAW); const float* w2 = p.in[13]; const float* a2 = p.in[15]; const float* g2 = p.in[16];
    for (int i = blockIdx.x * NTHREADS + wave * 64 + lane; i < NLORA * KLORA; i += gridDim.x * NTHREADS) { const int n = i >> 8, k = i & 255; float v = 0.f;
      if (n < 512) { if (k < 64) v = w2[k * 512 + n]; } else if (n < 1024) { if (k >= 64 && k < 128) v = a2[(k - 64) * 512 + n - 512]; } else { if (k >= 128) v = g2[(k - 128) * 512 + n - 1024]; }
      LW[i] = (bf16)f2bf(v); } }
  { float* b1p = (float*)(p.ws + WS_B1P); const float* pos = p.in[5]; const float* w1 = p.in[6]; const float* b1 = p.in[7];
    for (int o = gw; o < 256; o += NGW) { const int kv = o >> 7, j = o & 127; float s = 0.f;
      for (int k = lane; k < 2048; k += 64) s += pos[kv * 2048 + k] * w1[((size_t)kv * 2048 + k) * 128 + j];
      s = wsum(s); if (lane == 0) b1p[o] = s + b1[o]; } }
  { const float* x = p.in[0]; const float* g = p.in[1]; bf16* XN = (bf16*)(p.ws + WS_XN);
    for (int m = gw; m < M_; m += NGW) rms_row_to_bf16(x + (size_t)m * D_, g, XN + (size_t)m * D_, lane); }
}

__device__ __forceinline__ void phase_mid(const Params& p, LAS unsigned char* lds, int wave, int lane) {
  const int tid = wave * 64 + lane;
  {
    LAS bf16* blk = (LAS bf16*)lds;
    LAS float* hid = (LAS float*)(lds + 16 * 2056 * 2);
    const float* w2 = p.in[8]; const float* b2 = p.in[9]; const float* kg0 = p.in[4]; const float* b1p = (const float*)(p.ws + WS_B1P);
    const bf16* CW1T = (const bf16*)(p.ws + WS_CW1T);
    bf16* CMP = (bf16*)(p.ws + WS_CMP);
    const int col = lane & 15, q = lane >> 4;
    for (int it = blockIdx.x; it < 256; it += gridDim.x) {
      const int kv = it >> 7, slab = (it >> 5) & 3, ct = it & 31, c0 = ct * 16;
      const bf16* src = (const bf16*)(p.ws + WS_SLAB) + ((size_t)kv * 4 + slab) * (8192 * 64) + (size_t)c0 * 16 * 64;
      for (int i = tid; i < 16 * 256; i += NTHREADS) { const int c = i >> 8, ch8 = i & 255; v4u v = {0u, 0u, 0u, 0u}; if ((c0 + c) * 16 + (ch8 >> 3) < 8192) v = *(const v4u*)(src + (size_t)c * 1024 + ch8 * 8); *(LAS v4u*)(blk + c * 2056 + ch8 * 8) = v; }
      __syncthreads();
      {
        f32x4 acc0 = {0.f, 0.f, 0.f, 0.f}, acc1 = {0.f, 0.f, 0.f, 0.f};
        const bf16* bp = CW1T + ((size_t)kv * 128 + 16 * wave + col) * 2048 + 8 * q; const LAS bf16* ap = blk + col * 2056 + 8 * q;
#pragma unroll 8
        for (int ks = 0; ks < 64; ks += 2) {
          acc0 = __builtin_amdgcn_mfma_f32_16x16x32_bf16(*(const LAS bf16x8*)(ap + 32 * ks), *(const bf16x8*)(bp + 32 * ks), acc0, 0, 0, 0);
          acc1 = __builtin_amdgcn_mfma_f32_16x16x32_bf16(*(const LAS bf16x8*)(ap + 32 * ks + 32), *(const bf16x8*)(bp + 32 * ks + 32), acc1, 0, 0, 0); }
        const float bb = b1p[kv * 128 + 16 * wave + col];
#pragma unroll
        for (int r = 0; r < 4; ++r) hid[(4 * q + r) * 128 + 16 * wave + col] = gelu_tanh(acc0[r] + acc1[r] + bb);
      }
      __syncthreads();
#pragma unroll
      for (int cc = 0; cc < 2; ++cc) { const int c = wave * 2 + cc; float o = b2[kv * 64 + lane];
        for (int k = 0; k < 128; ++k) o += hid[c * 128 + k] * w2[((size_t)kv * 128 + k) * 64 + lane];
        if (kv == 0) { const float ss = wsum(o * o); o = o * rsqrtf(ss * (1.f / 64.f) + 1e-6f) * kg0[lane]; }
        CMP[(((size_t)kv * 4 + slab) * 512 + c0 + c) * 64 + lane] = (c0 + c < 511) ? (bf16)f2bf(o) : (bf16)0; }
      __syncthreads();
    }
  }
  {
    const bf16* RW = (const bf16*)(p.ws + WS_RW); bf16* ACT = (bf16*)(p.ws + WS_ACT); const float* mu = p.in[11];
    const int gw = blockIdx.x * NWAVES + wave, NGW = gridDim.x * NWAVES;
    for (int m = gw; m < M_; m += NGW) {
      const int t = m & (T_ - 1); const bf16* cur = RW + (size_t)m * 1792 + 1536 + lane * 4; float o[4];
#pragma unroll
      for (int i = 0; i < 4; ++i) { const float c = bf2f(cur[i]); const float pv = t > 0 ? bf2f(cur[i - 1792]) : 0.f; const float v = c + (pv - c) * mu[1536 + lane * 4 + i];
        o[i] = (lane < 16) ? tanhf(v) : (lane < 32) ? v : sigm(v); }
      *(unsigned long long*)(ACT + (size_t)m * 256 + lane * 4) = (unsigned long long)pk2(o[0], o[1]) | ((unsigned long long)pk2(o[2], o[3]) << 32);
    }
  }
}

__device__ __forceinline__ rwkv::Tensors rwkv_tensors(const Params& p) {
  const size_t CB = (size_t)16 * 128 * 4096; bf16* CH = (bf16*)p.out;
  rwkv::Tensors T{(const bf16*)(p.ws + WS_RW), (const bf16*)(p.ws + WS_LORA), p.in[11], p.in[12], p.in[14], p.in[17], p.in[18], p.in[19], p.in[20], p.in[21],
                  CH, CH + CB, CH + 2 * CB, CH + 3 * CB, (bf16*)(p.ws + WS_HT), (float*)(p.ws + WS_PC), (float*)(p.ws + WS_BON), (bf16*)(p.ws + WS_VM), (bf16*)(p.ws + WS_MIX)};
  return T;
}
__device__ __forceinline__ void phase_p1(const Params& p, LAS unsigned char* lds) {
  const rwkv::Tensors T = rwkv_tensors(p);
  for (int it = blockIdx.x; it < 16 * 128; it += gridDim.x) rwkv::p1_item(T, it >> 7, it & 127, lds);
}
__device__ __forceinline__ void phase_attn(const Params& p, LAS unsigned char* lds, int wave, int lane, int rep) {
  if (blockIdx.x < 16) {
    if (wave < 4) { const rwkv::Tensors T = rwkv_tensors(p); rwkv::scan_head(T, blockIdx.x, wave, lane); }
    __syncthreads();
  }
  const bf16* SL = (const bf16*)(p.ws + WS_SLAB); const size_t SS = (size_t)4 * 8192 * 64;
  nsa::Tensors T{(const bf16*)(p.ws + WS_Q), SL + 2 * SS, SL + 3 * SS, SL + 4 * SS, SL + 5 * SS, (const bf16*)(p.ws + WS_CMP), (const bf16*)(p.ws + WS_CMP) + (size_t)4 * 512 * 64,
                 (const float*)(p.ws + WS_GATES), p.in[10], (bf16*)(p.ws + WS_MIX)};
  unsigned* ctr = (unsigned*)(p.ws + WS_CTL) + rep;
  LAS unsigned* nxt = (LAS unsigned*)(lds + nsa::L_BYTES);
  for (;;) {
    if (wave == 0 && lane == 0) *nxt = atomicAdd(ctr, 1u);
    __syncthreads();
    const unsigned i = (unsigned)__builtin_amdgcn_readfirstlane((int)*nxt);
    __syncthreads();
    if (i >= 512u) break;
    nsa::unit(T, (int)(i & 1u), (int)((i >> 1) & 1u), 127 - (int)(i >> 2), lds);
  }
}
__device__ __forceinline__ void phase_p2(const Params& p, int wave, int lane) {
  const rwkv::Tensors T = rwkv_tensors(p);
  const int gw = blockIdx.x * NWAVES + wave, NGW = gridDim.x * NWAVES;
  for (int w = gw; w < 16 * 128 * 4; w += NGW) rwkv::p2_item(T, w >> 9, (w >> 2) & 127, w & 3, lane);
}

__device__ __forceinline__ void phase_rms2(const Params& p, int wave, int lane) {
  const int gw = blockIdx.x * NWAVES + wave, NGW = gridDim.x * NWAVES; bf16* XN = (bf16*)(p.ws + WS_XN);
  for (int m = gw; m < M_; m += NGW) rms_row_to_bf16(p.out + (size_t)m * D_, p.in[23], XN + (size_t)m * D_, lane);
}
constexpr int NPHASE = 11;
#ifndef REP_MASK
#define REP_MASK 0u
#endif
__global__ void __launch_bounds__(NTHREADS, 2) mk_fwd(Params p) {
  extern __shared__ __attribute__((aligned(16))) unsigned char lds_raw[];
  LAS unsigned char* lds = (LAS unsigned char*)lds_raw;
  cg::grid_group grid = cg::this_grid();
  volatile LAS unsigned* bst = (volatile LAS unsigned*)(lds + LDS_BYTES - 64);
  if (threadIdx.x < 16) bst[threadIdx.x] = 0u;
  mk_tid_init();
  __syncthreads();
  XcdBarrier xbar = xcd_barrier_post((unsigned*)(p.ws + WS_CTL) + 1024 + p.li * XCD_BAR_WORDS, bst);
  const int lo = p.ph_lo, hi = p.ph_hi;
#define IN(k) (lo <= (k) && (k) < hi)
#define SEAM(k) do { if (IN(k) && IN((k) + 1)) { if ((k) == 0) grid.sync(); else xcd_barrier(xbar); } } while (0)
  unsigned char* ws = p.ws;
#define LW int tid_ = mk_tid(); asm volatile("" : "+v"(tid_)); const int lane = tid_ & 63, wave = __builtin_amdgcn_readfirstlane(tid_ >> 6); (void)lane; (void)wave;
#define PH(k, ...) do { if (IN(k)) { _Pragma("unroll 1") for (int rep_ = 0; rep_ < 1 + (int)((REP_MASK >> (k)) & 1u); ++rep_) { if (rep_) grid.sync(); __VA_ARGS__ } } SEAM(k); } while (0)
  PH(0, { LW phase_prologue(p, lds, wave, lane); });
  PH(1, { pg8::Gemm g{(const pg8::bf16_t*)(ws + WS_XN), (const pg8::bf16_t*)(ws + WS_WIN), M_, NPROJ, D_}; pg8::StaticOrder S; S.init(M_, NPROJ, gridDim.x, blockIdx.x);
    pg8::EpiProj E{(pg8::bf16_t*)(ws + WS_Q), (pg8::bf16_t*)(ws + WS_SLAB), (pg8::bf16_t*)(ws + WS_RW), (float*)(ws + WS_GATES), p.in[3], p.in[4]};
    pg8::gemm_phase<pg8::EpiProj, pg8::StaticOrder, true, true>(lds, g, S, E); });
  PH(2, { LW phase_mid(p, lds, wave, lane); });
  PH(3, { pg8::Gemm g{(const pg8::bf16_t*)(ws + WS_ACT), (const pg8::bf16_t*)(ws + WS_LORAW), M_, NLORA, KLORA}; pg8::StaticOrder S; S.init(M_, NLORA, gridDim.x, blockIdx.x);
    pg8::EpiBf16<0> E{(pg8::bf16_t*)(ws + WS_LORA), NLORA, nullptr, 0, 0, 1.f};
    pg8::gemm_phase<pg8::EpiBf16<0>, pg8::StaticOrder, true, true>(lds, g, S, E); });
  PH(4, { phase_p1(p, lds); });
  PH(5, { LW phase_attn(p, lds, wave, lane, rep_); });
  PH(6, { LW phase_p2(p, wave, lane); });
  PH(7, { pg8::Gemm g{(const pg8::bf16_t*)(ws + WS_MIX), (const pg8::bf16_t*)(ws + WS_WOUT), M_, D_, D_}; pg8::StaticOrder S; S.init(M_, D_, gridDim.x, blockIdx.x);
    pg8::EpiResF32 E{p.in[0], p.out, D_};
    pg8::gemm_phase<pg8::EpiResF32, pg8::StaticOrder, true, true>(lds, g, S, E); });
  PH(8, { LW phase_rms2(p, wave, lane); });
  PH(9, { pg8::Gemm g{(const pg8::bf16_t*)(ws + WS_XN), (const pg8::bf16_t*)(ws + WS_WUP), 66 * 256, 2 * DFF, D_}; pg8::StaticOrder S; S.init(66 * 256, 2 * DFF, gridDim.x, blockIdx.x);
    pg8::EpiConvGate E{(pg8::bf16_t*)(ws + WS_ACT2), p.in[25], p.in[26]};
    pg8::gemm_phase<pg8::EpiConvGate, pg8::StaticOrder, true, true, 1>(lds, g, S, E); });
  if (IN(10)) { pg8::Gemm g{(const pg8::bf16_t*)(ws + WS_ACT2), (const pg8::bf16_t*)(ws + WS_WDN), M_, D_, DFF}; pg8::StaticOrder S; S.init(M_, D_, gridDim.x, blockIdx.x);
    pg8::EpiResF32 E{p.out, p.out, D_};
    pg8::gemm_phase<pg8::EpiResF32, pg8::StaticOrder, true, true>(lds, g, S, E); }
#undef PH
#undef IN
#undef SEAM
}
}

#ifndef MK_N_LAUNCHES
#define MK_N_LAUNCHES 1
#endif
extern "C" void kernel_launch(void* const* d_in, const int* in_sizes, int n_in, void* d_out, int out_size, void* d_ws, size_t ws_size, hipStream_t stream) {
  static int grid = 0;
  if (grid == 0) {
    if (n_in != 28 || out_size != M_ * D_ || ws_size < WS_END) { fprintf(stderr, "kernel_launch: unexpected shapes (n_in %d out %d ws %zu)\n", n_in, out_size, ws_size); grid = -1; return; }
    int dev = 0, cus = 0, per_cu = 0; hipGetDevice(&dev); hipDeviceGetAttribute(&cus, hipDeviceAttributeMultiprocessorCount, dev);
    if (hipFuncSetAttribute((const void*)mk_fwd, hipFuncAttributeMaxDynamicSharedMemorySize, LDS_BYTES) != hipSuccess) { fprintf(stderr, "kernel_launch: hipFuncSetAttribute failed\n"); grid = -1; return; }
    if (hipOccupancyMaxActiveBlocksPerMultiprocessor(&per_cu, (const void*)mk_fwd, NTHREADS, LDS_BYTES) != hipSuccess || per_cu < 1) { fprintf(stderr, "kernel_launch: occupancy query says %d\n", per_cu); (void)hipGetLastError(); per_cu = 1; }
    grid = cus;
    fprintf(stderr, "kernel_launch: cus %d per_cu %d grid %d\n", cus, per_cu, grid);
  }
  if (grid < 0) return;
  Params p{};
  for (int i = 0; i < 28; ++i) p.in[i] = (const float*)d_in[i];
  p.out = (float*)d_out; p.ws = (unsigned char*)d_ws;
#ifndef PROBE_PHASE
#define PROBE_PHASE -1
#endif
  if (hipMemsetAsync((char*)d_ws + WS_CTL, 0, 65536, stream) != hipSuccess) { fprintf(stderr, "kernel_launch: memset failed\n"); return; }
  const int nl = (PROBE_PHASE >= 0) ? 3 : MK_N_LAUNCHES;
  for (int li = 0; li < nl; ++li) {
    if (PROBE_PHASE >= 0) { p.ph_lo = li == 0 ? 0 : (li == 1 ? PROBE_PHASE : PROBE_PHASE + 1); p.ph_hi = li == 0 ? PROBE_PHASE + 1 : (li == 1 ? PROBE_PHASE + 1 : NPHASE); if (p.ph_lo >= p.ph_hi) continue; }
    else { p.ph_lo = (MK_N_LAUNCHES == 1) ? 0 : li; p.ph_hi = (MK_N_LAUNCHES == 1) ? NPHASE : li + 1; }
    p.li = li; void* args[] = {&p};
    hipError_t e = hipLaunchCooperativeKernel((const void*)mk_fwd, dim3(grid), dim3(NTHREADS), args, LDS_BYTES, stream);
    if (e != hipSuccess) { fprintf(stderr, "kernel_launch: cooperative launch %d failed: %s\n", li, hipGetErrorString(e)); break; }
  }
}
```

Baseline: 1.165 ms.

## Restructure NSA attention pipeline, RWKV scan block, and per-slab work queues

Reorganizes the NSA attention unit with a three-slot K and two-slot V prefetch pipeline, software-pipelined QK/softmax/PV, a shrunken LDS layout, and a padded importance table to avoid bank conflicts. The RWKV scan becomes a whole-block routine, and p2 items process four row blocks per wave while reusing loaded state and norm weights. The attention work queue is split into per-slab counters with a home slab per block to improve cache locality. It also adds a custom ds_bpermute shuffle and recomputes lane indices inside the epilogues. Probe hooks (DUP_* macros and PROBE_SUB) are included, which adds complexity and some risk of desynchronisation bugs.

```diff
diff --git a/kernel.hip b/kernel.hip
--- a/kernel.hip
+++ b/kernel.hip
@@ -9,6 +9,11 @@
 __device__ __forceinline__ int mk_slot() { return (int)(__builtin_amdgcn_s_getreg((5 << 11) | 4) & 63u); }
 __device__ __forceinline__ void mk_tid_init() { if ((threadIdx.x & 63u) == 0u) *(volatile MK_LAS int*)(MK_TIDTAB + 4 * mk_slot()) = (int)(threadIdx.x >> 6); }
 __device__ __forceinline__ int mk_tid() { const int w = __builtin_amdgcn_readfirstlane(*(volatile MK_LAS int*)(MK_TIDTAB + 4 * mk_slot())); int l; asm volatile("v_mbcnt_lo_u32_b32 %0, -1, 0\n\tv_mbcnt_hi_u32_b32 %0, -1, %0" : "=v"(l)); return w * 64 + l; }
+__device__ __forceinline__ int mk_lane() { int l; asm volatile("v_mbcnt_lo_u32_b32 %0, -1, 0\n\tv_mbcnt_hi_u32_b32 %0, -1, %0" : "=v"(l)); return l; }
+__device__ __forceinline__ float mk_shx(float v, int m) { return __int_as_float(__builtin_amdgcn_ds_bpermute((mk_lane() ^ m) << 2, __float_as_int(v))); }
+__device__ __forceinline__ int mk_shx(int v, int m) { return __builtin_amdgcn_ds_bpermute((mk_lane() ^ m) << 2, v); }
+__device__ __forceinline__ unsigned mk_shx(unsigned v, int m) { return (unsigned)__builtin_amdgcn_ds_bpermute((mk_lane() ^ m) << 2, (int)v); }
+#define __shfl_xor(v, m) mk_shx((v), (m))
 namespace pg8 {
 #define PG8_LAS __attribute__((address_space(3)))
 typedef unsigned short bf16_t;
@@ -52,7 +57,8 @@
 template <int ACT  > struct EpiBf16 {
     static constexpr bool PERM = true, AFTER_DRAIN = false; static_assert(ACT == 0 || ACT == 1, "EpiBf16: ACT is 0 (none) or 1 (gelu_pk)");
     bf16_t* O; int ldc; const float* bias; int split_cols; size_t split_stride; float scale0;
-    __device__ __forceinline__ void operator()(const f32x4 (&acc)[2][2][4][2], const Unit& u, int wr, int wc, int fr, int fq) const {
+    __device__ __forceinline__ void operator()(const f32x4 (&acc)[2][2][4][2], const Unit& u, int wr, int wc, int, int) const {
+        const int l_ = mk_lane(), fr = l_ & 15, fq = l_ >> 4;
         const int row0 = u.pm * BM + wr * 64 + fr; int colt = u.pn * BM; bf16_t* base = O;
         float sc = 1.f; if (split_cols) { const int t = colt / split_cols; base += (size_t)t * split_stride; colt -= t * split_cols; if (t == 0) sc = scale0; }
         const int col0 = colt + wc * 32 + 8 * fq, bcol0 = u.pn * BM + wc * 32 + 8 * fq;
@@ -76,7 +82,8 @@
 struct EpiResF32 {
     static constexpr bool PERM = false, AFTER_DRAIN = false;
     const float* base; float* out; int ldc;
-    __device__ __forceinline__ void operator()(const f32x4 (&acc)[2][2][4][2], const Unit& u, int wr, int wc, int fr, int fq) const {
+    __device__ __forceinline__ void operator()(const f32x4 (&acc)[2][2][4][2], const Unit& u, int wr, int wc, int, int) const {
+        const int l_ = mk_lane(), fr = l_ & 15, fq = l_ >> 4;
         const int row0 = u.pm * BM + wr * 64 + fr, col0 = u.pn * BM + wc * 32 + 4 * fq;
 #pragma unroll
         for (int ai = 0; ai < 2; ++ai)
@@ -91,7 +98,8 @@
 struct EpiConvGate {
     static constexpr bool PERM = true, AFTER_DRAIN = false;
     bf16_t* ACT2; const float* cw; const float* cb;
-    __device__ __forceinline__ void operator()(f32x4 (&acc)[2][2][4][2], const Unit& u, int wr, int wc, int fr, int fq) const {
+    __device__ __forceinline__ void operator()(f32x4 (&acc)[2][2][4][2], const Unit& u, int wr, int wc, int, int) const {
+        const int l_ = mk_lane(), fr = l_ & 15, fq = l_ >> 4;
         const int b = u.pm / 33, it = u.pm % 33, tb = it * 252 - 2 + wr * 126 + fr * 8, j0 = 128 * u.pn + 32 * wc + 8 * fq;
         if (tb < 0) {
 #pragma unroll
@@ -129,7 +137,8 @@
 struct EpiProj {
     static constexpr bool PERM = true, AFTER_DRAIN = false; static constexpr float QS = 0.125f * 1.4426950408889634f;
     bf16_t* Q; bf16_t* SLAB;   bf16_t* RW; float* GATES; const float* qg; const float* kg;
-    __device__ __forceinline__ void operator()(const f32x4 (&acc)[2][2][4][2], const Unit& u, int wr, int wc, int fr, int fq) const {
+    __device__ __forceinline__ void operator()(const f32x4 (&acc)[2][2][4][2], const Unit& u, int wr, int wc, int, int) const {
+        const int l_ = mk_lane(), fr = l_ & 15, fq = l_ >> 4;
         const int grp = 4 * u.pn + wc;
         if (grp >= 49) return;
         const int row0 = u.pm * BM + wr * 64 + fr, d0 = 8 * fq;
@@ -311,7 +320,7 @@
 constexpr float LOG2E = 1.4426950408889634f;
 constexpr float QSCALE = 0.125f * LOG2E;
 constexpr float NEGBIG = -1e30f;
-constexpr int L_K = 0, L_V = 16384, L_IMP = 32768, L_SELM = 65536, L_TAB = 66560, L_WSF = 69120, L_OST = 71168, L_BYTES = 136704;
+constexpr int L_K = 0, L_V = 24576, L_OST = 49152, L_IMP = L_OST, L_SELM = 114688, L_TAB = 115712, L_WSF = 118272, L_BYTES = 120320;
 constexpr int TOPN = 16;
 
 struct Tensors { const bf16* Q; const bf16* KS; const bf16* VS; const bf16* KW; const bf16* VW; const bf16* KC; const bf16* VC; const float* gates; const float* rel_bias; bf16* MIX; };
@@ -332,6 +341,104 @@
 __device__ __forceinline__ void issue_tile(NLAS unsigned char* lds, int slot, const bf16* Kb, const bf16* Vb, int row0, int wid, int lane, bool withV) {
   dma16(Kb + (size_t)(row0 + lane) * 64 + wid * 8, lds + L_K + slot * 8192 + wid * 1024);
   if (withV) dma16(Vb + (size_t)(row0 + 16 * (wid & 3) + (lane >> 2)) * 64 + (wid >> 2) * 32 + (lane & 3) * 8, lds + L_V + slot * 8192 + wid * 1024);
+}
+
+__device__ __forceinline__ void issue_k(NLAS unsigned char* lds, int slot, const bf16* Kb, int row0, int wid, int lane) { dma16(Kb + (size_t)(row0 + lane) * 64 + wid * 8, lds + L_K + slot * 8192 + wid * 1024); }
+__device__ __forceinline__ void issue_v(NLAS unsigned char* lds, int slot, const bf16* Vb, int row0, int wid, int lane) { dma16(Vb + (size_t)(row0 + 16 * (wid & 3) + (lane >> 2)) * 64 + (wid >> 2) * 32 + (lane & 3) * 8, lds + L_V + slot * 8192 + wid * 1024); }
+__device__ __forceinline__ void qk_tile(NLAS unsigned char* lds, int slot, const bf16x8 (&qr)[4], float cinit, f32x16& p0, f32x16& p1, int lane) {
+  const int r32 = lane & 31, hi = lane >> 5;
+#pragma unroll
+  for (int r = 0; r < 16; ++r) { p0[r] = cinit; p1[r] = cinit; }
+  const NLAS unsigned char* kb = lds + L_K + slot * 8192 + hi * 1024 + r32 * 16;
+#pragma unroll
+  for (int d0 = 0; d0 < 4; ++d0) {
+    const bf16x8 b0 = *(const NLAS bf16x8*)(kb + d0 * 2048), b1 = *(const NLAS bf16x8*)(kb + d0 * 2048 + 512);
+    p0 = __builtin_amdgcn_mfma_f32_32x32x16_bf16(b0, qr[d0], p0, 0, 0, 0);
+    p1 = __builtin_amdgcn_mfma_f32_32x32x16_bf16(b1, qr[d0], p1, 0, 0, 0);
+  }
+}
+__device__ __forceinline__ float soft_pv(NLAS unsigned char* lds, int slot, f32x16& p0, f32x16& p1, f32x16& o0, f32x16& o1, float& mhat, float& lsum,
+                                         bool near, int dq, int dmax, const NLAS float* tabr, NLAS float* wsf, int lane) {
+  const int r32 = lane & 31, hi = lane >> 5;
+  if (near) {
+#pragma unroll
+    for (int r = 0; r < 16; ++r) {
+      const int kk = crow(r, hi);
+      { const int d = dq - kk; const bool vis = (d >= 0) && (d < dmax); const int idx = d < 0 ? 0 : (d > 128 ? 128 : d); const float v = p0[r] + tabr[idx]; p0[r] = vis ? v : NEGBIG; }
+      { const int d = dq - (kk + 32); const bool vis = (d >= 0) && (d < dmax); const int idx = d < 0 ? 0 : (d > 128 ? 128 : d); const float v = p1[r] + tabr[idx]; p1[r] = vis ? v : NEGBIG; }
+    }
+  }
+  float dl = 0.f;
+  {
+    float a = fmaxf(fmaxf(p0[0], p0[1]), p1[0]), b = fmaxf(fmaxf(p0[2], p0[3]), p1[1]); a = fmaxf(fmaxf(a, p1[2]), p1[3]);
+#pragma unroll
+    for (int r = 4; r < 16; r += 4) { a = fmaxf(fmaxf(a, p0[r]), p0[r + 1]); b = fmaxf(fmaxf(b, p0[r + 2]), p0[r + 3]); a = fmaxf(fmaxf(a, p1[r]), p1[r + 1]); b = fmaxf(fmaxf(b, p1[r + 2]), p1[r + 3]); }
+    float rm = fmaxf(a, b);
+    { auto rr = __builtin_amdgcn_permlane32_swap(__float_as_uint(rm), __float_as_uint(rm), false, false); rm = fmaxf(__uint_as_float(rr[0]), __uint_as_float(rr[1])); }
+    if (__any(rm > 8.f)) {
+      dl = fmaxf(rm, 0.f); mhat += dl;
+#pragma unroll
+      for (int r = 0; r < 16; ++r) { p0[r] -= dl; p1[r] -= dl; }
+      const float f = __builtin_amdgcn_exp2f(-dl); lsum *= f;
+      if (hi == 0) wsf[r32] = f;
+      asm volatile("s_waitcnt lgkmcnt(0)" ::: "memory");
+#pragma unroll
+      for (int r = 0; r < 16; ++r) { const float fr = wsf[crow(r, hi)]; o0[r] *= fr; o1[r] *= fr; }
+      asm volatile("s_waitcnt lgkmcnt(0)" ::: "memory");
+    }
+  }
+#pragma unroll
+  for (int r = 0; r < 16; ++r) { p0[r] = __builtin_amdgcn_exp2f(p0[r]); p1[r] = __builtin_amdgcn_exp2f(p1[r]); }
+  { float s = 0.f;
+#pragma unroll
+    for (int r = 0; r < 16; ++r) s += p0[r] + p1[r];
+    lsum += s; }
+  u32x4 pw[4];
+#pragma unroll
+  for (int k = 0; k < 4; ++k) { pw[0][k] = cvtpk(p0[2 * k], p0[2 * k + 1]); pw[1][k] = cvtpk(p0[8 + 2 * k], p0[8 + 2 * k + 1]); pw[2][k] = cvtpk(p1[2 * k], p1[2 * k + 1]); pw[3][k] = cvtpk(p1[8 + 2 * k], p1[8 + 2 * k + 1]); }
+  const NLAS unsigned char* vp = lds + L_V + slot * 8192 + ((lane >> 4) & 1) * 32 + (lane & 3) * 8 + (4 * hi + ((lane & 15) >> 2)) * 64;
+#pragma unroll
+  for (int ks = 0; ks < 4; ++ks) {
+    const bf16x8 pa = __builtin_bit_cast(bf16x8, pw[ks]);
+    { const s16x4 lo = vtr(vp + ks * 1024), hh = vtr(vp + ks * 1024 + 512); const bf16x8 vf = {lo[0], lo[1], lo[2], lo[3], hh[0], hh[1], hh[2], hh[3]};
+      o0 = __builtin_amdgcn_mfma_f32_32x32x16_bf16(pa, vf, o0, 0, 0, 0); }
+    { const s16x4 lo = vtr(vp + 4096 + ks * 1024), hh = vtr(vp + 4096 + ks * 1024 + 512); const bf16x8 vf = {lo[0], lo[1], lo[2], lo[3], hh[0], hh[1], hh[2], hh[3]};
+      o1 = __builtin_amdgcn_mfma_f32_32x32x16_bf16(pa, vf, o1, 0, 0, 0); }
+  }
+  return dl;
+}
+template <bool WIN>
+__device__ __forceinline__ void run_branch(NLAS unsigned char* lds, const bf16* Kb, const bf16* Vb, int j0, int n, int qb, int t, const bf16x8 (&qr)[4], unsigned long long mlo, unsigned long long mhi,
+                                           float b31, const NLAS float* tabr, f32x16& o0, f32x16& o1, float& mhat, float& lsum, NLAS float* wsf, int wid, int lane) {
+  issue_k(lds, 0, Kb, 64 * j0, wid, lane); issue_v(lds, 0, Vb, 64 * j0, wid, lane);
+  if (n > 1) { issue_k(lds, 1, Kb, 64 * (j0 + 1), wid, lane); issue_v(lds, 1, Vb, 64 * (j0 + 1), wid, lane); }
+  if (n > 2) issue_k(lds, 2, Kb, 64 * (j0 + 2), wid, lane);
+  NSA_WAITBAR();
+  auto is_near = [&](int j) -> bool { return WIN ? ((j + 2 >= qb) || (j + 8 == qb)) : (j + 2 >= qb); };
+  auto lane_on = [&](int j) -> bool { return WIN ? true : ((((j < 64 ? mlo : mhi) >> (j & 63)) & 1ull) != 0ull); };
+  f32x16 pc0, pc1;
+  qk_tile(lds, 0, qr, lane_on(j0) ? ((is_near(j0) ? 0.f : b31) - mhat) : NEGBIG, pc0, pc1, lane);
+  int sk = 0;
+  for (int tt = 0; tt < n; ++tt) {
+    const int j = j0 + tt; const int s1 = sk == 2 ? 0 : sk + 1, s2 = sk == 0 ? 2 : sk - 1;
+    int nissued = 0;
+    if (tt + 3 < n) { issue_k(lds, sk, Kb, 64 * (j + 3), wid, lane); ++nissued; }
+    if (tt + 2 < n) { issue_v(lds, s2, Vb, 64 * (j + 2), wid, lane); ++nissued; }
+    f32x16 pn0, pn1;
+    const bool more = tt + 1 < n;
+    if (more) qk_tile(lds, s1, qr, lane_on(j + 1) ? ((is_near(j + 1) ? 0.f : b31) - mhat) : NEGBIG, pn0, pn1, lane);
+    const float dl = soft_pv(lds, sk, pc0, pc1, o0, o1, mhat, lsum, is_near(j), t - 64 * j, WIN ? 512 : (1 << 30), tabr, wsf, lane);
+    if (more) {
+      if (__any(dl > 0.f)) {
+#pragma unroll
+        for (int r = 0; r < 16; ++r) { pn0[r] -= dl; pn1[r] -= dl; } }
+      pc0 = pn0; pc1 = pn1;
+    }
+    if (nissued == 2) asm volatile("s_waitcnt vmcnt(2) lgkmcnt(0)\n\ts_barrier" ::: "memory");
+    else if (nissued == 1) asm volatile("s_waitcnt vmcnt(1) lgkmcnt(0)\n\ts_barrier" ::: "memory");
+    else NSA_WAITBAR();
+    sk = s1;
+  }
 }
 
 template <int PASS>
@@ -417,8 +524,9 @@
 }
 
 template <bool FIRST>
-__device__ __forceinline__ void add_scaled(NLAS float* stg, const f32x16& o0, const f32x16& o1, float fac, NLAS float* wsf, int lane) {
-  const int r32 = lane & 31, hi = lane >> 5;
+__device__ __forceinline__ void add_scaled(NLAS unsigned char* lds, const f32x16& o0, const f32x16& o1, float fac) {
+  const int tid = mk_tid(), lane = tid & 63, wid = tid >> 6, r32 = lane & 31, hi = lane >> 5;
+  NLAS float* wsf = (NLAS float*)(lds + L_WSF) + wid * 64; NLAS float* stg = (NLAS float*)(lds + L_OST) + wid * 2048;
   if (hi == 0) wsf[r32] = fac;
   asm volatile("s_waitcnt lgkmcnt(0)" ::: "memory");
 #pragma unroll
@@ -429,6 +537,10 @@
 }
 __device__ __forceinline__ float merge_halves_sum(float v) { auto rr = __builtin_amdgcn_permlane32_swap(__float_as_uint(v), __float_as_uint(v), false, false); return __uint_as_float(rr[0]) + __uint_as_float(rr[1]); }
 
+__device__ __forceinline__ float gate_at(const Tensors& T, int b, int g, int qb, int k) {
+  const int tid = mk_tid(), wid = tid >> 6, t = 64 * qb + 32 * (wid & 1) + (tid & 31), h = 4 * g + (wid >> 1);
+  return T.gates[((size_t)b * 8192 + t) * 32 + h * 3 + k];
+}
 __device__ __forceinline__ void unit(const Tensors& T, int b, int g, int qb, NLAS unsigned char* lds) {
   int tid_ = mk_tid(); asm volatile("" : "+v"(tid_));
   const int tid = tid_, lane = tid & 63, wid = __builtin_amdgcn_readfirstlane(tid >> 6), r32 = lane & 31, hi = lane >> 5;
@@ -438,12 +550,10 @@
   NLAS float* wsf = (NLAS float*)(lds + L_WSF) + wid * 64; const NLAS float* tabr = tab + hr * 132;
   const bool dotopk = qb >= TOPN;
   for (int i = tid; i < 4 * 129; i += 512) { const int rr = i / 129, d = i % 129; tab[rr * 132 + d] = T.rel_bias[t5bucket(d) * 8 + 4 * g + rr] * LOG2E; }
-  if (dotopk) for (int i = tid; i < 64 * 128; i += 512) imp[i] = 0u;
+  if (dotopk) for (int i = tid; i < 64 * 129; i += 512) imp[i] = 0u;
   bf16x8 qr[4];
 #pragma unroll
   for (int d0 = 0; d0 < 4; ++d0) qr[d0] = *(const bf16x8*)(T.Q + tok * 512 + h * 64 + d0 * 16 + hi * 8);
-  const float* gp = T.gates + tok * 32 + h * 3; const float g_c = gp[0], g_s = gp[1], g_w = gp[2];
-  NLAS float* stg = (NLAS float*)(lds + L_OST) + wid * 2048;
   const bf16* KC = T.KC + (size_t)slab * 512 * 64; const bf16* VC = T.VC + (size_t)slab * 512 * 64;
   const bf16* KS = T.KS + (size_t)slab * 8192 * 64; const bf16* VS = T.VS + (size_t)slab * 8192 * 64;
   const bf16* KW = T.KW + (size_t)slab * 8192 * 64; const bf16* VW = T.VW + (size_t)slab * 8192 * 64;
@@ -460,6 +570,12 @@
     tile_compute<1>(lds, ct & 1, qr, o0, o1, mhat, lsum, near ? 0.f : b31, true, near, t - 31 - 1024 * ct, 16, 1 << 30, tabr, 0.f, nullptr, 0, wsf, lane);
     NSA_WAITBAR();
   }
+#if defined(DUP_CMP1)
+  { float dm = 0.f, dls = 0.f; issue_tile(lds, 0, KC, VC, 0, wid, lane, false); NSA_WAITBAR();
+    for (int ct = 0; ct < nct; ++ct) { if (ct + 1 < nct) issue_tile(lds, (ct + 1) & 1, KC, VC, 64 * (ct + 1), wid, lane, false); const bool near = ct + 2 >= nct;
+      tile_compute<1>(lds, ct & 1, qr, o0, o1, dm, dls, near ? 0.f : b31, true, near, t - 31 - 1024 * ct, 16, 1 << 30, tabr, 0.f, nullptr, 0, wsf, lane); NSA_WAITBAR(); }
+    asm volatile("" :: "v"(dm), "v"(dls)); }
+#endif
   lsum = merge_halves_sum(lsum);
   const float invl_c = lsum > 0.f ? 1.f / lsum : 0.f;
   issue_tile(lds, 0, KC, VC, 0, wid, lane, true);
@@ -467,22 +583,36 @@
   for (int ct = 0; ct < nct; ++ct) {
     if (ct + 1 < nct) issue_tile(lds, (ct + 1) & 1, KC, VC, 64 * (ct + 1), wid, lane, true);
     const bool near = ct + 2 >= nct;
-    tile_compute<2>(lds, ct & 1, qr, o0, o1, mhat, lsum, near ? 0.f : b31, true, near, t - 31 - 1024 * ct, 16, 1 << 30, tabr, invl_c, dotopk ? imp + qq * 128 : nullptr, 16 * ct, wsf, lane);
+    tile_compute<2>(lds, ct & 1, qr, o0, o1, mhat, lsum, near ? 0.f : b31, true, near, t - 31 - 1024 * ct, 16, 1 << 30, tabr, invl_c, dotopk ? imp + qq * 129 : nullptr, 16 * ct, wsf, lane);
     NSA_WAITBAR();
   }
-  add_scaled<true>(stg, o0, o1, g_c, wsf, lane);
+#if defined(DUP_CMP2)
+  { f32x16 d0 = o0, d1 = o1; float dls = 0.f; issue_tile(lds, 0, KC, VC, 0, wid, lane, true); NSA_WAITBAR();
+    for (int ct = 0; ct < nct; ++ct) { if (ct + 1 < nct) issue_tile(lds, (ct + 1) & 1, KC, VC, 64 * (ct + 1), wid, lane, true); const bool near = ct + 2 >= nct;
+      tile_compute<2>(lds, ct & 1, qr, d0, d1, mhat, dls, near ? 0.f : b31, true, near, t - 31 - 1024 * ct, 16, 1 << 30, tabr, invl_c, nullptr, 16 * ct, wsf, lane); NSA_WAITBAR(); }
+    asm volatile("" :: "v"(d0), "v"(d1)); }
+#endif
   {
     const int q = tid >> 3, part = tid & 7; unsigned bits = 0u;
     if (dotopk) {
       unsigned key[16];
 #pragma unroll
-      for (int i = 0; i < 16; ++i) { const int n = 16 * part + i; const unsigned v = imp[q * 128 + n]; key[i] = (n >= 1 && n <= qb - 2) ? ((v << 7) | (unsigned)(127 - n)) : 0u; }
+      for (int i = 0; i < 16; ++i) { const int n = 16 * part + i; const unsigned v = imp[q * 129 + n]; key[i] = (n >= 1 && n <= qb - 2) ? ((v << 7) | (unsigned)(127 - n)) : 0u; }
       unsigned thr = 0u;
       for (int bit = 31; bit >= 0; --bit) { const unsigned cand = thr | (1u << bit); int cnt = 0;
 #pragma unroll
         for (int i = 0; i < 16; ++i) cnt += (key[i] >= cand) ? 1 : 0;
         cnt += __shfl_xor(cnt, 1); cnt += __shfl_xor(cnt, 2); cnt += __shfl_xor(cnt, 4);
         if (cnt >= TOPN - 3) thr = cand; }
+#if defined(DUP_TOPK)
+      { unsigned thr2 = 0u;
+        for (int bit = 31; bit >= 0; --bit) { const unsigned cand = thr2 | (1u << bit); int cnt = 0;
+#pragma unroll
+          for (int i = 0; i < 16; ++i) cnt += (key[i] >= cand) ? 1 : 0;
+          cnt += __shfl_xor(cnt, 1); cnt += __shfl_xor(cnt, 2); cnt += __shfl_xor(cnt, 4);
+          if (cnt >= TOPN - 3) thr2 = cand; }
+        asm volatile("" :: "v"(thr2)); }
+#endif
 #pragma unroll
       for (int i = 0; i < 16; ++i) { const int n = 16 * part + i; if ((key[i] >= thr && key[i] != 0u) || n == 0 || n == qb || n == qb - 1) bits |= 1u << i; }
     } else {
@@ -491,38 +621,33 @@
     }
     ((NLAS unsigned short*)selm)[q * 8 + part] = (unsigned short)bits;
   }
-  issue_tile(lds, 0, KS, VS, 0, wid, lane, true);
   NSA_WAITBAR();
   const unsigned long long mlo = (unsigned long long)selm[qq * 4 + 0] | ((unsigned long long)selm[qq * 4 + 1] << 32), mhi = (unsigned long long)selm[qq * 4 + 2] | ((unsigned long long)selm[qq * 4 + 3] << 32);
+  add_scaled<true>(lds, o0, o1, gate_at(T, b, g, qb, 0));
   mhat = 0.f; lsum = 0.f;
 #pragma unroll
   for (int r = 0; r < 16; ++r) { o0[r] = 0.f; o1[r] = 0.f; }
-  for (int j = 0; j <= qb; ++j) {
-    if (j < qb) issue_tile(lds, (j + 1) & 1, KS, VS, 64 * (j + 1), wid, lane, true);
-    const bool near = j + 2 >= qb; const bool sel = (((j < 64 ? mlo : mhi) >> (j & 63)) & 1ull) != 0ull;
-    tile_compute<0>(lds, j & 1, qr, o0, o1, mhat, lsum, near ? 0.f : b31, sel, near, t - 64 * j, 1, 1 << 30, tabr, 0.f, nullptr, 0, wsf, lane);
-    NSA_WAITBAR();
-  }
+  run_branch<false>(lds, KS, VS, 0, qb + 1, qb, t, qr, mlo, mhi, b31, tabr, o0, o1, mhat, lsum, wsf, wid, lane);
+#if defined(DUP_SEL)
+  { f32x16 d0 = o0, d1 = o1; float dm = 0.f, dls = 0.f; run_branch<false>(lds, KS, VS, 0, qb + 1, qb, t, qr, mlo, mhi, b31, tabr, d0, d1, dm, dls, wsf, wid, lane); asm volatile("" :: "v"(d0), "v"(d1), "v"(dls)); }
+#endif
   lsum = merge_halves_sum(lsum);
-  add_scaled<false>(stg, o0, o1, lsum > 0.f ? g_s / lsum : 0.f, wsf, lane);
+  add_scaled<false>(lds, o0, o1, lsum > 0.f ? gate_at(T, b, g, qb, 1) / lsum : 0.f);
   const int jw0 = qb >= 8 ? qb - 8 : 0;
-  issue_tile(lds, jw0 & 1, KW, VW, 64 * jw0, wid, lane, true);
-  NSA_WAITBAR();
   mhat = 0.f; lsum = 0.f;
 #pragma unroll
   for (int r = 0; r < 16; ++r) { o0[r] = 0.f; o1[r] = 0.f; }
-  for (int j = jw0; j <= qb; ++j) {
-    if (j < qb) issue_tile(lds, (j + 1) & 1, KW, VW, 64 * (j + 1), wid, lane, true);
-    const bool near = (j + 2 >= qb) || (j + 8 == qb);
-    tile_compute<0>(lds, j & 1, qr, o0, o1, mhat, lsum, near ? 0.f : b31, true, near, t - 64 * j, 1, 512, tabr, 0.f, nullptr, 0, wsf, lane);
-    NSA_WAITBAR();
-  }
+  run_branch<true>(lds, KW, VW, jw0, qb - jw0 + 1, qb, t, qr, mlo, mhi, b31, tabr, o0, o1, mhat, lsum, wsf, wid, lane);
+#if defined(DUP_WIN)
+  { f32x16 d0 = o0, d1 = o1; float dm = 0.f, dls = 0.f; run_branch<true>(lds, KW, VW, jw0, qb - jw0 + 1, qb, t, qr, mlo, mhi, b31, tabr, d0, d1, dm, dls, wsf, wid, lane); asm volatile("" :: "v"(d0), "v"(d1), "v"(dls)); }
+#endif
   lsum = merge_halves_sum(lsum);
-  add_scaled<false>(stg, o0, o1, lsum > 0.f ? g_w / lsum : 0.f, wsf, lane);
+  add_scaled<false>(lds, o0, o1, lsum > 0.f ? gate_at(T, b, g, qb, 2) / lsum : 0.f);
   {
-    bf16* Ow = T.MIX + ((size_t)b * 8192 + t0 + 32 * qh) * 1024 + h * 64;
-#pragma unroll
-    for (int i = 0; i < 4; ++i) { const int row = i * 8 + (lane >> 3), ch = lane & 7; const NLAS float* sp = stg + row * 64 + ch * 8;
+    const int tid2 = mk_tid(), lane2 = tid2 & 63, wid2 = tid2 >> 6; const NLAS float* stg2 = (const NLAS float*)(lds + L_OST) + wid2 * 2048;
+    bf16* Ow = T.MIX + ((size_t)b * 8192 + 64 * qb + 32 * (wid2 & 1)) * 1024 + (4 * g + (wid2 >> 1)) * 64;
+#pragma unroll
+    for (int i = 0; i < 4; ++i) { const int row = i * 8 + (lane2 >> 3), ch = lane2 & 7; const NLAS float* sp = stg2 + row * 64 + ch * 8;
       u32x4 v; v.x = cvtpk(sp[0], sp[1]); v.y = cvtpk(sp[2], sp[3]); v.z = cvtpk(sp[4], sp[5]); v.w = cvtpk(sp[6], sp[7]); *(u32x4*)(Ow + (size_t)row * 1024 + ch * 8) = v; }
   }
   NSA_WAITBAR();
@@ -727,69 +852,142 @@
   __syncthreads();
 }
 
+struct ScanOps { bf16x4 ga[4][4]; bf16x4 ha[4]; f32x4 pc[4]; };
+__device__ __forceinline__ void scan_load(const Tensors& T, size_t item, int v, int col, int q, ScanOps& o) {
+  const bf16* Gp = T.G + item * 4096; const bf16* Hp = T.HADD + item * 4096 + v * 64; const float* Pp = T.PC + item * 64;
+#pragma unroll
+  for (int kb = 0; kb < 4; ++kb) { o.ha[kb] = *(const bf16x4*)(Hp + 16 * kb + 4 * q); o.pc[kb] = *(const f32x4*)(Pp + 16 * kb + 4 * q);
+#pragma unroll
+    for (int mb = 0; mb < 4; ++mb) o.ga[kb][mb] = *(const bf16x4*)(Gp + (16 * kb + col) * 64 + 16 * mb + 4 * q); }
+}
+__device__ __forceinline__ void scan_step(const Tensors& T, size_t item, int v, int q, const ScanOps& o, f32x4 (&acc)[4]) {
+  bf16x4 hb[4];
+#pragma unroll
+  for (int kb = 0; kb < 4; ++kb) { hb[kb] = pack4(acc[kb]); *(bf16x4*)(T.HT + item * 4096 + v * 64 + 16 * kb + 4 * q) = hb[kb]; }
+  f32x4 nw[4];
+#pragma unroll
+  for (int kb = 0; kb < 4; ++kb) {
+#pragma unroll
+    for (int r = 0; r < 4; ++r) nw[kb][r] = o.pc[kb][r] * acc[kb][r] + bf2f((bf16)o.ha[kb][r]);
+#pragma unroll
+    for (int mb = 0; mb < 4; ++mb) nw[kb] = mfma16(o.ga[kb][mb], hb[mb], nw[kb]);
+  }
+#pragma unroll
+  for (int kb = 0; kb < 4; ++kb) acc[kb] = nw[kb];
+}
 __device__ __forceinline__ void scan_head(const Tensors& T, int bh, int wv, int lane) {
   const int col = lane & 15, q = lane >> 4, v = 16 * wv + col;
   f32x4 acc[4];
 #pragma unroll
   for (int kb = 0; kb < 4; ++kb) acc[kb] = (f32x4){0.f, 0.f, 0.f, 0.f};
-  for (int ch = 0; ch < 128; ++ch) {
-    const size_t item = (size_t)bh * 128 + ch;
-    const bf16* Gp = T.G + item * 4096; const bf16* Hp = T.HADD + item * 4096 + v * 64; const float* Pp = T.PC + item * 64;
-    bf16x4 ga[4][4]; bf16x4 ha[4]; f32x4 pc[4];
-#pragma unroll
-    for (int kb = 0; kb < 4; ++kb) { ha[kb] = *(const bf16x4*)(Hp + 16 * kb + 4 * q); pc[kb] = *(const f32x4*)(Pp + 16 * kb + 4 * q);
-#pragma unroll
-      for (int mb = 0; mb < 4; ++mb) ga[kb][mb] = *(const bf16x4*)(Gp + (16 * kb + col) * 64 + 16 * mb + 4 * q); }
-    bf16x4 hb[4];
-#pragma unroll
-    for (int kb = 0; kb < 4; ++kb) { hb[kb] = pack4(acc[kb]); *(bf16x4*)(T.HT + item * 4096 + v * 64 + 16 * kb + 4 * q) = hb[kb]; }
-    f32x4 nw[4];
-#pragma unroll
-    for (int kb = 0; kb < 4; ++kb) {
-#pragma unroll
-      for (int r = 0; r < 4; ++r) nw[kb][r] = pc[kb][r] * acc[kb][r] + bf2f((bf16)ha[kb][r]);
-#pragma unroll
-      for (int mb = 0; mb < 4; ++mb) nw[kb] = mfma16(ga[kb][mb], hb[mb], nw[kb]);
-    }
-#pragma unroll
-    for (int kb = 0; kb < 4; ++kb) acc[kb] = nw[kb];
-  }
-}
-
-__device__ __forceinline__ void p2_item(const Tensors& T, int bh, int ch, int ib, int lane) {
+  const size_t it0 = (size_t)bh * 128;
+  ScanOps A, B, C;
+  scan_load(T, it0, v, col, q, A); scan_load(T, it0 + 1, v, col, q, B);
+  for (int ch = 0; ch < 126; ch += 3) {
+    scan_load(T, it0 + ch + 2, v, col, q, C); scan_step(T, it0 + ch, v, q, A, acc);
+    scan_load(T, it0 + ch + 3, v, col, q, A); scan_step(T, it0 + ch + 1, v, q, B, acc);
+    scan_load(T, it0 + ch + 4, v, col, q, B); scan_step(T, it0 + ch + 2, v, q, C, acc);
+  }
+  scan_step(T, it0 + 126, v, q, A, acc); scan_step(T, it0 + 127, v, q, B, acc);
+}
+
+constexpr int SC_ROWB = 144, SC_G = 0, SC_H = 64 * SC_ROWB, SC_P = 2 * 64 * SC_ROWB, SC_SLOT = 2 * 64 * SC_ROWB + 256;
+struct ScanStage { u32x4 g[2], h[2], p; };
+__device__ __forceinline__ void scan_stage_load(const Tensors& T, size_t item, int lw, int lane, ScanStage& st) {
+#pragma unroll
+  for (int j = 0; j < 2; ++j) { const int c = lw * 128 + j * 64 + lane;
+    st.g[j] = *(const u32x4*)(T.G + item * 4096 + (size_t)c * 8); st.h[j] = *(const u32x4*)(T.HADD + item * 4096 + (size_t)c * 8); }
+  if (lw == 0 && lane < 16) st.p = *(const u32x4*)(T.PC + item * 64 + lane * 4);
+}
+__device__ __forceinline__ void scan_stage_store(RLAS unsigned char* slot, int lw, int lane, const ScanStage& st) {
+#pragma unroll
+  for (int j = 0; j < 2; ++j) { const int c = lw * 128 + j * 64 + lane; const int off = (c >> 3) * SC_ROWB + (c & 7) * 16;
+    *(RLAS u32x4*)(slot + SC_G + off) = st.g[j]; *(RLAS u32x4*)(slot + SC_H + off) = st.h[j]; }
+  if (lw == 0 && lane < 16) *(RLAS u32x4*)(slot + SC_P + lane * 16) = st.p;
+}
+__device__ __forceinline__ void scan_block(const Tensors& T, int bh, RLAS unsigned char* lds, int wave, int lane) {
+  const size_t it0 = (size_t)bh * 128; const bool loader = wave >= 4; const int lw = wave - 4;
+  const int col = lane & 15, q = lane >> 4, v = 16 * (wave & 3) + col;
+  f32x4 acc[4];
+#pragma unroll
+  for (int kb = 0; kb < 4; ++kb) acc[kb] = (f32x4){0.f, 0.f, 0.f, 0.f};
+  ScanStage st[8];
+  if (loader) {
+#pragma unroll
+    for (int d = 0; d < 8; ++d) scan_stage_load(T, it0 + d, lw, lane, st[d]);
+    scan_stage_store(lds, lw, lane, st[0]);
+    scan_stage_load(T, it0 + 8, lw, lane, st[0]);
+  }
+  __syncthreads();
+  for (int s0 = 0; s0 < 128; s0 += 8) {
+#pragma unroll
+    for (int d = 0; d < 8; ++d) {
+      const int s = s0 + d; const int slot_c = s % 3, slot_n = (s + 1) % 3;
+      if (loader) {
+        if (s + 1 < 128) scan_stage_store(lds + slot_n * SC_SLOT, lw, lane, st[(d + 1) & 7]);
+        if (s + 9 < 128) scan_stage_load(T, it0 + s + 9, lw, lane, st[(d + 1) & 7]);
+      } else {
+        const RLAS unsigned char* sl = lds + slot_c * SC_SLOT; const size_t item = it0 + s;
+        bf16x4 hb[4];
+#pragma unroll
+        for (int kb = 0; kb < 4; ++kb) { hb[kb] = pack4(acc[kb]); *(bf16x4*)(T.HT + item * 4096 + v * 64 + 16 * kb + 4 * q) = hb[kb]; }
+        f32x4 nw[4];
+#pragma unroll
+        for (int kb = 0; kb < 4; ++kb) {
+          const bf16x4 ha = *(const RLAS bf16x4*)(sl + SC_H + v * SC_ROWB + (16 * kb + 4 * q) * 2); const f32x4 pc = *(const RLAS f32x4*)(sl + SC_P + (16 * kb + 4 * q) * 4);
+#pragma unroll
+          for (int r = 0; r < 4; ++r) nw[kb][r] = pc[r] * acc[kb][r] + bf2f((bf16)ha[r]);
+#pragma unroll
+          for (int mb = 0; mb < 4; ++mb) nw[kb] = mfma16(*(const RLAS bf16x4*)(sl + SC_G + (16 * kb + col) * SC_ROWB + (16 * mb + 4 * q) * 2), hb[mb], nw[kb]);
+        }
+#pragma unroll
+        for (int kb = 0; kb < 4; ++kb) acc[kb] = nw[kb];
+      }
+      __syncthreads();
+    }
+  }
+}
+
+__device__ __forceinline__ void p2_item(const Tensors& T, int bh, int ch, int lane) {
   const int col = lane & 15, q = lane >> 4, b = bh >> 3, h = bh & 7; const size_t item = (size_t)bh * 128 + ch;
-  const int i = 16 * ib + col, t = ch * 64 + i; const size_t m = (size_t)b * 8192 + t;
-  const bf16* RWp = T.RWM + item * 4096 + i * 64 + 8 * q; const bf16* HTp = T.HT + item * 4096 + col * 64 + 8 * q;
-  const bf16x8 rb0 = *(const bf16x8*)RWp, rb1 = *(const bf16x8*)(RWp + 32);
-  f32x4 y[4];
-#pragma unroll
-  for (int vt = 0; vt < 4; ++vt) { const bf16x4 y0 = *(const bf16x4*)(T.Y0 + item * 4096 + i * 64 + 16 * vt + 4 * q);
-#pragma unroll
-    for (int r = 0; r < 4; ++r) y[vt][r] = bf2f((bf16)y0[r]);
-    y[vt] = mfma32(*(const bf16x8*)(HTp + vt * 16 * 64), rb0, y[vt]); y[vt] = mfma32(*(const bf16x8*)(HTp + vt * 16 * 64 + 32), rb1, y[vt]); }
-  const float bo = T.BON[item * 64 + i]; float vmix[4][4];
-#pragma unroll
-  for (int vt = 0; vt < 4; ++vt) { const bf16x4 v4 = *(const bf16x4*)(T.VM + item * 4096 + i * 64 + 16 * vt + 4 * q);
-#pragma unroll
-    for (int r = 0; r < 4; ++r) vmix[vt][r] = bf2f((bf16)v4[r]); }
-  float s = 0.f;
-#pragma unroll
-  for (int vt = 0; vt < 4; ++vt) s += (y[vt][0] + y[vt][1]) + (y[vt][2] + y[vt][3]);
-  s += __shfl_xor(s, 16); s += __shfl_xor(s, 32);
-  const float mean = s * (1.f / 64.f); float qq = 0.f;
-#pragma unroll
-  for (int vt = 0; vt < 4; ++vt)
-#pragma unroll
-    for (int r = 0; r < 4; ++r) { const float d = y[vt][r] - mean; qq += d * d; }
-  qq += __shfl_xor(qq, 16); qq += __shfl_xor(qq, 32);
-  const float rstd = rsqrtf(qq * (1.f / 64.f) + 64e-5f);
-#pragma unroll
-  for (int vt = 0; vt < 4; ++vt) { const int c = h * 64 + 16 * vt + 4 * q;
-    const f32x4 lw = *(const f32x4*)(T.ln_w + c), lb = *(const f32x4*)(T.ln_b + c); const bf16x4 g4 = *(const bf16x4*)(T.LORA + m * 1536 + 1024 + c);
-    f32x4 o;
-#pragma unroll
-    for (int r = 0; r < 4; ++r) o[r] = ((y[vt][r] - mean) * rstd * lw[r] + lb[r] + bo * vmix[vt][r]) * bf2f((bf16)g4[r]);
-    *(bf16x4*)(T.MIX + m * 1024 + 512 + c) = pack4(o); }
+  const bf16* HTp = T.HT + item * 4096 + col * 64 + 8 * q;
+  bf16x8 ha[4][2];
+#pragma unroll
+  for (int vt = 0; vt < 4; ++vt) { ha[vt][0] = *(const bf16x8*)(HTp + vt * 16 * 64); ha[vt][1] = *(const bf16x8*)(HTp + vt * 16 * 64 + 32); }
+  f32x4 lw[4], lb[4];
+#pragma unroll
+  for (int vt = 0; vt < 4; ++vt) { const int c = h * 64 + 16 * vt + 4 * q; lw[vt] = *(const f32x4*)(T.ln_w + c); lb[vt] = *(const f32x4*)(T.ln_b + c); }
+#pragma unroll 1
+  for (int ib = 0; ib < 4; ++ib) {
+    const int i = 16 * ib + col, t = ch * 64 + i; const size_t m = (size_t)b * 8192 + t;
+    const bf16* RWp = T.RWM + item * 4096 + i * 64 + 8 * q;
+    const bf16x8 rb0 = *(const bf16x8*)RWp, rb1 = *(const bf16x8*)(RWp + 32);
+    f32x4 y[4];
+#pragma unroll
+    for (int vt = 0; vt < 4; ++vt) { const bf16x4 y0 = *(const bf16x4*)(T.Y0 + item * 4096 + i * 64 + 16 * vt + 4 * q);
+#pragma unroll
+      for (int r = 0; r < 4; ++r) y[vt][r] = bf2f((bf16)y0[r]);
+      y[vt] = mfma32(ha[vt][0], rb0, y[vt]); y[vt] = mfma32(ha[vt][1], rb1, y[vt]); }
+    const float bo = T.BON[item * 64 + i];
+    float s = 0.f;
+#pragma unroll
+    for (int vt = 0; vt < 4; ++vt) s += (y[vt][0] + y[vt][1]) + (y[vt][2] + y[vt][3]);
+    s += __shfl_xor(s, 16); s += __shfl_xor(s, 32);
+    const float mean = s * (1.f / 64.f); float qq = 0.f;
+#pragma unroll
+    for (int vt = 0; vt < 4; ++vt)
+#pragma unroll
+      for (int r = 0; r < 4; ++r) { const float d = y[vt][r] - mean; qq += d * d; }
+    qq += __shfl_xor(qq, 16); qq += __shfl_xor(qq, 32);
+    const float rstd = rsqrtf(qq * (1.f / 64.f) + 64e-5f);
+#pragma unroll
+    for (int vt = 0; vt < 4; ++vt) { const int c = h * 64 + 16 * vt + 4 * q;
+      const bf16x4 g4 = *(const bf16x4*)(T.LORA + m * 1536 + 1024 + c); const bf16x4 v4 = *(const bf16x4*)(T.VM + item * 4096 + i * 64 + 16 * vt + 4 * q);
+      f32x4 o;
+#pragma unroll
+      for (int r = 0; r < 4; ++r) o[r] = ((y[vt][r] - mean) * rstd * lw[vt][r] + lb[vt][r] + bo * bf2f((bf16)v4[r])) * bf2f((bf16)g4[r]);
+      *(bf16x4*)(T.MIX + m * 1024 + 512 + c) = pack4(o); }
+  }
 }
 }
 namespace {
@@ -981,7 +1179,7 @@
       {
         f32x4 acc0 = {0.f, 0.f, 0.f, 0.f}, acc1 = {0.f, 0.f, 0.f, 0.f};
         const bf16* bp = CW1T + ((size_t)kv * 128 + 16 * wave + col) * 2048 + 8 * q; const LAS bf16* ap = blk + col * 2056 + 8 * q;
-#pragma unroll 8
+#pragma unroll 16
         for (int ks = 0; ks < 64; ks += 2) {
           acc0 = __builtin_amdgcn_mfma_f32_16x16x32_bf16(*(const LAS bf16x8*)(ap + 32 * ks), *(const bf16x8*)(bp + 32 * ks), acc0, 0, 0, 0);
           acc1 = __builtin_amdgcn_mfma_f32_16x16x32_bf16(*(const LAS bf16x8*)(ap + 32 * ks + 32), *(const bf16x8*)(bp + 32 * ks + 32), acc1, 0, 0, 0); }
@@ -1023,27 +1221,32 @@
 }
 __device__ __forceinline__ void phase_attn(const Params& p, LAS unsigned char* lds, int wave, int lane, int rep) {
   if (blockIdx.x < 16) {
-    if (wave < 4) { const rwkv::Tensors T = rwkv_tensors(p); rwkv::scan_head(T, blockIdx.x, wave, lane); }
-    __syncthreads();
-  }
+    { const rwkv::Tensors T = rwkv_tensors(p); rwkv::scan_block(T, blockIdx.x, lds, wave, lane); }
+  }
+  if (p.pad == 1) return;
+  if (p.pad == 2 && blockIdx.x < 16) { }
   const bf16* SL = (const bf16*)(p.ws + WS_SLAB); const size_t SS = (size_t)4 * 8192 * 64;
   nsa::Tensors T{(const bf16*)(p.ws + WS_Q), SL + 2 * SS, SL + 3 * SS, SL + 4 * SS, SL + 5 * SS, (const bf16*)(p.ws + WS_CMP), (const bf16*)(p.ws + WS_CMP) + (size_t)4 * 512 * 64,
                  (const float*)(p.ws + WS_GATES), p.in[10], (bf16*)(p.ws + WS_MIX)};
-  unsigned* ctr = (unsigned*)(p.ws + WS_CTL) + rep;
-  LAS unsigned* nxt = (LAS unsigned*)(lds + nsa::L_BYTES);
-  for (;;) {
-    if (wave == 0 && lane == 0) *nxt = atomicAdd(ctr, 1u);
-    __syncthreads();
-    const unsigned i = (unsigned)__builtin_amdgcn_readfirstlane((int)*nxt);
-    __syncthreads();
-    if (i >= 512u) break;
-    nsa::unit(T, (int)(i & 1u), (int)((i >> 1) & 1u), 127 - (int)(i >> 2), lds);
+  unsigned* ctr = (unsigned*)(p.ws + WS_CTL) + rep * 4;
+  const int home = (blockIdx.x & 7) >> 1;
+  for (int qi = 0; qi < 4; ++qi) {
+    const int slab = (home + qi) & 3;
+    for (;;) {
+      int noff = nsa::L_BYTES; asm volatile("" : "+s"(noff)); LAS unsigned* nxt = (LAS unsigned*)(lds + noff);
+      if (mk_tid() == 0) *nxt = atomicAdd(ctr + slab, 1u);
+      __syncthreads();
+      const unsigned i = (unsigned)__builtin_amdgcn_readfirstlane((int)*nxt);
+      __syncthreads();
+      if (i >= 128u) break;
+      nsa::unit(T, slab >> 1, slab & 1, 127 - (int)i, lds);
+    }
   }
 }
 __device__ __forceinline__ void phase_p2(const Params& p, int wave, int lane) {
   const rwkv::Tensors T = rwkv_tensors(p);
   const int gw = blockIdx.x * NWAVES + wave, NGW = gridDim.x * NWAVES;
-  for (int w = gw; w < 16 * 128 * 4; w += NGW) rwkv::p2_item(T, w >> 9, (w >> 2) & 127, w & 3, lane);
+  for (int w = gw; w < 16 * 128; w += NGW) rwkv::p2_item(T, w >> 7, w & 127, lane);
 }
 
 __device__ __forceinline__ void phase_rms2(const Params& p, int wave, int lane) {
@@ -1113,6 +1316,9 @@
   Params p{};
   for (int i = 0; i < 28; ++i) p.in[i] = (const float*)d_in[i];
   p.out = (float*)d_out; p.ws = (unsigned char*)d_ws;
+#ifndef PROBE_SUB
+#define PROBE_SUB 0
+#endif
 #ifndef PROBE_PHASE
 #define PROBE_PHASE -1
 #endif
@@ -1121,7 +1327,7 @@
   for (int li = 0; li < nl; ++li) {
     if (PROBE_PHASE >= 0) { p.ph_lo = li == 0 ? 0 : (li == 1 ? PROBE_PHASE : PROBE_PHASE + 1); p.ph_hi = li == 0 ? PROBE_PHASE + 1 : (li == 1 ? PROBE_PHASE + 1 : NPHASE); if (p.ph_lo >= p.ph_hi) continue; }
     else { p.ph_lo = (MK_N_LAUNCHES == 1) ? 0 : li; p.ph_hi = (MK_N_LAUNCHES == 1) ? NPHASE : li + 1; }
-    p.li = li; void* args[] = {&p};
+    p.li = li; p.pad = (PROBE_PHASE == 5 && li == 1) ? PROBE_SUB : 0; void* args[] = {&p};
     hipError_t e = hipLaunchCooperativeKernel((const void*)mk_fwd, dim3(grid), dim3(NTHREADS), args, LDS_BYTES, stream);
     if (e != hipSuccess) { fprintf(stderr, "kernel_launch: cooperative launch %d failed: %s\n", li, hipGetErrorString(e)); break; }
   }
```

New measurement: 1.084 ms. 1.08x faster.
